# Kernel tuning notes

Measured on AMD Instinct MI355X. Metric: run time of the kernel, lower is better.

## Reference

```python
import jax
import jax.numpy as jnp
from jax import lax


D_MODEL = 1024
BATCH = 8
SEQ = 4096
DEPTH = 2

GRID_W = 64
CTX_LEN = 256
HEAD_DIM = 64
FOURIER_GROUPS = 4
FOURIER_GROUP_DIM = 64
FOURIER_WIDTH = FOURIER_GROUPS * FOURIER_GROUP_DIM
SWA_HEADS = 6
SWA_KV_HEADS = 2
SWA_Q_WIDTH = SWA_HEADS * HEAD_DIM
SWA_KV_WIDTH = SWA_KV_HEADS * HEAD_DIM
WINDOW = 128
BLOCK = 128
MLA_HEADS = 6
MLA_NOPE_DIM = 64
MLA_ROPE_DIM = 32
MLA_V_DIM = 64
MLA_Q_RANK = 256
MLA_KV_RANK = 128
MLA_SCALE = (MLA_NOPE_DIM + MLA_ROPE_DIM) ** -0.5
D_MIX = FOURIER_WIDTH + SWA_Q_WIDTH + MLA_HEADS * MLA_V_DIM
OFF_SWA_Q = FOURIER_WIDTH
OFF_SWA_K = OFF_SWA_Q + SWA_Q_WIDTH
OFF_SWA_V = OFF_SWA_K + SWA_KV_WIDTH
OFF_MLA_CQ = OFF_SWA_V + SWA_KV_WIDTH
OFF_MLA_CKV = OFF_MLA_CQ + MLA_Q_RANK
OFF_MLA_KR = OFF_MLA_CKV + MLA_KV_RANK
D_IN = OFF_MLA_KR + MLA_ROPE_DIM
IN_SPLITS = (OFF_SWA_Q, OFF_SWA_K, OFF_SWA_V, OFF_MLA_CQ, OFF_MLA_CKV, OFF_MLA_KR)
D_FF = 4 * D_MODEL
ROPE_THETA = 10000.0
NORM_EPS = 1e-6
NEG_INF = -1e30


def rms_norm(x, g):
    xf = x.astype(jnp.float32)
    y = xf * lax.rsqrt(jnp.mean(xf * xf, axis=-1, keepdims=True) + NORM_EPS)
    return (y * g.astype(jnp.float32)).astype(x.dtype)


def modulate(h, shift, scale):
    return h * (1 + scale) + shift


def axial_rope_tables(rows, dim):
    r, col = jnp.meshgrid(jnp.arange(rows, dtype=jnp.float32), jnp.arange(GRID_W, dtype=jnp.float32), indexing='ij')
    r = r.reshape(-1)
    col = col.reshape(-1)
    n_freq = dim // 4
    inv_freq = ROPE_THETA ** (-jnp.arange(n_freq, dtype=jnp.float32) / n_freq)
    ang = jnp.concatenate([r[:, None] * inv_freq[None, :], col[:, None] * inv_freq[None, :]], axis=-1)
    return jnp.cos(ang), jnp.sin(ang)


def apply_rope(x, cos, sin):
    half = x.shape[-1] // 2
    xf = x.astype(jnp.float32)
    x1, x2 = xf[..., :half], xf[..., half:]
    c, s = cos[:, None, :], sin[:, None, :]
    return jnp.concatenate([x1 * c - x2 * s, x1 * s + x2 * c], axis=-1).astype(x.dtype)


def fourier_mix(f, w_f):
    B_, S_, _ = f.shape
    fg = f.reshape(B_, S_, FOURIER_GROUPS, FOURIER_GROUP_DIM).astype(jnp.float32)
    spec = jnp.fft.fft2(fg, axes=(1, 3), norm='ortho').real.astype(f.dtype)
    out = jnp.einsum('bsgc,gcd->bsgd', spec, w_f)
    return out.reshape(B_, S_, FOURIER_WIDTH)


def softmax_with_sink(logits, sink_kg):
    sk = jnp.broadcast_to(sink_kg.astype(jnp.float32)[:, :, None, None], logits.shape[:-1] + (1,))
    p = jax.nn.softmax(jnp.concatenate([logits, sk], axis=-1), axis=-1)
    return p[..., :-1]


def swa_latent(q, k, v, k_ctx, v_ctx, sink):
    B_, S_, H, d = q.shape
    G = H // SWA_KV_HEADS
    nb = S_ // BLOCK
    qb = q.reshape(B_, nb, BLOCK, SWA_KV_HEADS, G, d)
    pad = ((0, 0), (BLOCK, BLOCK), (0, 0), (0, 0))
    kp = jnp.pad(k, pad).reshape(B_, nb + 2, BLOCK, SWA_KV_HEADS, d)
    vp = jnp.pad(v, pad).reshape(B_, nb + 2, BLOCK, SWA_KV_HEADS, d)
    kb = jnp.concatenate([kp[:, :-2], kp[:, 1:-1], kp[:, 2:]], axis=2)
    vb = jnp.concatenate([vp[:, :-2], vp[:, 1:-1], vp[:, 2:]], axis=2)
    scale = d ** -0.5
    s_loc = jnp.einsum('bnqkgd,bnjkd->bnkgqj', qb, kb).astype(jnp.float32) * scale
    s_ctx = jnp.einsum('bnqkgd,bckd->bnkgqc', qb, k_ctx).astype(jnp.float32) * scale
    qpos = jnp.arange(nb)[:, None] * BLOCK + jnp.arange(BLOCK)[None, :]
    kpos = jnp.arange(nb)[:, None] * BLOCK - BLOCK + jnp.arange(3 * BLOCK)[None, :]
    rel = kpos[:, None, :] - qpos[:, :, None]
    valid = (jnp.abs(rel) <= WINDOW) & (kpos[:, None, :] >= 0) & (kpos[:, None, :] < S_)
    s_loc = jnp.where(valid[None, :, None, None, :, :], s_loc, NEG_INF)
    p = softmax_with_sink(jnp.concatenate([s_loc, s_ctx], axis=-1), sink.reshape(SWA_KV_HEADS, G)).astype(v.dtype)
    o = (jnp.einsum('bnkgqj,bnjkd->bnqkgd', p[..., :3 * BLOCK], vb)
         + jnp.einsum('bnkgqc,bckd->bnqkgd', p[..., 3 * BLOCK:], v_ctx))
    return o.reshape(B_, S_, H * d)


def swa_context(q, k, v, sink):
    B_, L, H, d = q.shape
    G = H // SWA_KV_HEADS
    qg = q.reshape(B_, L, SWA_KV_HEADS, G, d)
    s = jnp.einsum('bqkgd,bckd->bkgqc', qg, k).astype(jnp.float32) * (d ** -0.5)
    p = softmax_with_sink(s, sink.reshape(SWA_KV_HEADS, G)).astype(v.dtype)
    o = jnp.einsum('bkgqc,bckd->bqkgd', p, v)
    return o.reshape(B_, L, H * d)


def mla_queries(cq, q_norm, w_uq):
    B_, S_, _ = cq.shape
    q = (rms_norm(cq, q_norm) @ w_uq).reshape(B_, S_, MLA_HEADS, MLA_NOPE_DIM + MLA_ROPE_DIM)
    return q[..., :MLA_NOPE_DIM], q[..., MLA_NOPE_DIM:]


def mla_keys_values(ckv, kv_norm, w_ukv):
    B_, S_, _ = ckv.shape
    kv = (rms_norm(ckv, kv_norm) @ w_ukv).reshape(B_, S_, MLA_HEADS, MLA_NOPE_DIM + MLA_V_DIM)
    return kv[..., :MLA_NOPE_DIM], kv[..., MLA_NOPE_DIM:]


def mla_latent(qn, qr, kn, kr, v, kn_c, kr_c, v_c):
    B_, S_, H, _ = qn.shape
    nb = S_ // BLOCK

    def blocks(t):
        return t.reshape(B_, nb, BLOCK, *t.shape[2:]).swapaxes(0, 1)

    def one_block(qs):
        qn_i, qr_i = qs
        s_lat = jnp.einsum('bqhd,bkhd->bhqk', qn_i, kn) + jnp.einsum('bqhr,bkr->bhqk', qr_i, kr)
        s_ctx = jnp.einsum('bqhd,bchd->bhqc', qn_i, kn_c) + jnp.einsum('bqhr,bcr->bhqc', qr_i, kr_c)
        logits = jnp.concatenate([s_lat, s_ctx], axis=-1).astype(jnp.float32) * MLA_SCALE
        p = jax.nn.softmax(logits, axis=-1).astype(v.dtype)
        return (jnp.einsum('bhqk,bkhd->bqhd', p[..., :S_], v)
                + jnp.einsum('bhqc,bchd->bqhd', p[..., S_:], v_c))

    o = lax.map(one_block, (blocks(qn), blocks(qr)))
    return o.swapaxes(0, 1).reshape(B_, S_, H * MLA_V_DIM)


def mla_context(qn, qr, kn, kr, v):
    B_, L, H, _ = qn.shape
    s = jnp.einsum('bqhd,bkhd->bhqk', qn, kn) + jnp.einsum('bqhr,bkr->bhqk', qr, kr)
    p = jax.nn.softmax(s.astype(jnp.float32) * MLA_SCALE, axis=-1).astype(v.dtype)
    return jnp.einsum('bhqk,bkhd->bqhd', p, v).reshape(B_, L, H * MLA_V_DIM)


def squared_relu_mlp(h, w1, w2):
    return jnp.square(jax.nn.relu(h @ w1)) @ w2


def setup_inputs(seed: int = 0) -> dict:
    key = jax.random.key(seed)
    ks = jax.random.split(key, 20)

    def nrm(k, shape, scale):
        return jax.random.normal(k, shape, jnp.float32) * scale

    return {
        'x': nrm(ks[0], (BATCH, SEQ, D_MODEL), 1.0),
        'c': nrm(ks[1], (BATCH, D_MODEL), 1.0),
        'ctx': nrm(ks[2], (BATCH, CTX_LEN, D_MODEL), 1.0),
        'c_ctx': nrm(ks[3], (D_MODEL,), 1.0),
        'w_ada': nrm(ks[4], (DEPTH, D_MODEL, 6 * D_MODEL), 0.5 * D_MODEL ** -0.5),
        'b_ada': nrm(ks[5], (DEPTH, 6 * D_MODEL), 0.02),
        'norm1_g': 1.0 + nrm(ks[6], (DEPTH, D_MODEL), 0.05),
        'norm2_g': 1.0 + nrm(ks[7], (DEPTH, D_MODEL), 0.05),
        'w_in': nrm(ks[8], (DEPTH, D_MODEL, D_IN), D_MODEL ** -0.5),
        'w_fourier': nrm(ks[9], (DEPTH, FOURIER_GROUPS, FOURIER_GROUP_DIM, FOURIER_GROUP_DIM), FOURIER_GROUP_DIM ** -0.5),
        'swa_sink': nrm(ks[10], (DEPTH, SWA_HEADS), 0.5),
        'mla_q_norm': 1.0 + nrm(ks[11], (DEPTH, MLA_Q_RANK), 0.05),
        'w_uq': nrm(ks[12], (DEPTH, MLA_Q_RANK, MLA_HEADS * (MLA_NOPE_DIM + MLA_ROPE_DIM)), MLA_Q_RANK ** -0.5),
        'mla_kv_norm': 1.0 + nrm(ks[13], (DEPTH, MLA_KV_RANK), 0.05),
        'w_ukv': nrm(ks[14], (DEPTH, MLA_KV_RANK, MLA_HEADS * (MLA_NOPE_DIM + MLA_V_DIM)), MLA_KV_RANK ** -0.5),
        'w_out': nrm(ks[15], (DEPTH, D_MIX, D_MODEL), D_MIX ** -0.5),
        'w_mlp1': nrm(ks[16], (DEPTH, D_MODEL, D_FF), D_MODEL ** -0.5),
        'w_mlp2': nrm(ks[17], (DEPTH, D_FF, D_MODEL), D_FF ** -0.5),
        'final_norm_g': 1.0 + nrm(ks[18], (D_MODEL,), 0.05),
    }


def reference(x, c, ctx, c_ctx, w_ada, b_ada, norm1_g, norm2_g, w_in, w_fourier, swa_sink,
              mla_q_norm, w_uq, mla_kv_norm, w_ukv, w_out, w_mlp1, w_mlp2, final_norm_g):
    B_, S_, _ = x.shape
    L = ctx.shape[1]
    rows = S_ // GRID_W
    cos_h, sin_h = axial_rope_tables(rows, HEAD_DIM)
    cos_r, sin_r = axial_rope_tables(rows, MLA_ROPE_DIM)
    silu_c = jax.nn.silu(c)
    silu_cc = jax.nn.silu(c_ctx)[None, :]
    h, hc = x, ctx
    for l in range(DEPTH):
        last = l == DEPTH - 1
        mod = (silu_c @ w_ada[l] + b_ada[l])[:, None, :]
        mod_c = (silu_cc @ w_ada[l] + b_ada[l])[:, None, :]
        sh1, sc1, g1, sh2, sc2, g2 = jnp.split(mod, 6, axis=-1)
        csh1, csc1, cg1, csh2, csc2, cg2 = jnp.split(mod_c, 6, axis=-1)

        u = modulate(rms_norm(h, norm1_g[l]), sh1, sc1) @ w_in[l]
        uc = modulate(rms_norm(hc, norm1_g[l]), csh1, csc1) @ w_in[l]
        f, q, k, v, cq, ckv, kr = jnp.split(u, IN_SPLITS, axis=-1)
        fc, qc, kc, vc, cqc, ckvc, krc = jnp.split(uc, IN_SPLITS, axis=-1)

        q = apply_rope(q.reshape(B_, S_, SWA_HEADS, HEAD_DIM), cos_h, sin_h)
        k = apply_rope(k.reshape(B_, S_, SWA_KV_HEADS, HEAD_DIM), cos_h, sin_h)
        v = v.reshape(B_, S_, SWA_KV_HEADS, HEAD_DIM)
        kc = kc.reshape(B_, L, SWA_KV_HEADS, HEAD_DIM)
        vc = vc.reshape(B_, L, SWA_KV_HEADS, HEAD_DIM)
        swa_out = swa_latent(q, k, v, kc, vc, swa_sink[l])

        qn, qr = mla_queries(cq, mla_q_norm[l], w_uq[l])
        qr = apply_rope(qr, cos_r, sin_r)
        kn, mv = mla_keys_values(ckv, mla_kv_norm[l], w_ukv[l])
        kr = apply_rope(kr[:, :, None, :], cos_r, sin_r)[:, :, 0, :]
        knc, mvc = mla_keys_values(ckvc, mla_kv_norm[l], w_ukv[l])
        mla_out = mla_latent(qn, qr, kn, kr, mv, knc, krc, mvc)

        mix = jnp.concatenate([fourier_mix(f, w_fourier[l]), swa_out, mla_out], axis=-1) @ w_out[l]
        h = h + g1 * mix
        h = h + g2 * squared_relu_mlp(modulate(rms_norm(h, norm2_g[l]), sh2, sc2), w_mlp1[l], w_mlp2[l])

        if not last:
            qc = qc.reshape(B_, L, SWA_HEADS, HEAD_DIM)
            qnc, qrc = mla_queries(cqc, mla_q_norm[l], w_uq[l])
            mix_c = jnp.concatenate([fourier_mix(fc, w_fourier[l]),
                                     swa_context(qc, kc, vc, swa_sink[l]),
                                     mla_context(qnc, qrc, knc, krc, mvc)], axis=-1) @ w_out[l]
            hc = hc + cg1 * mix_c
            hc = hc + cg2 * squared_relu_mlp(modulate(rms_norm(hc, norm2_g[l]), csh2, csc2), w_mlp1[l], w_mlp2[l])
    return rms_norm(h, final_norm_g)
```

## Files before the change

### kernel.hip

```cpp
#include <hip/hip_runtime.h>
#include <hip/hip_cooperative_groups.h>
#include <stdint.h>
#include <stdio.h>
namespace cg = cooperative_groups;
#ifndef MEGA
#define MEGA 1
#endif
#ifndef PROBE_PH
#define PROBE_PH 0
#endif

typedef unsigned short bf16_t;
constexpr int D = 1024, NB = 8, S = 4096, L = 256, DEPTH = 2;
constexpr int ML = NB * S, MC = NB * L, MT = ML + MC;
constexpr int DIN = 1312, DFF = 4096;
constexpr int OFF_Q = 256, OFF_K = 640, OFF_V = 768, OFF_CQ = 896, OFF_CKV = 1152, OFF_KR = 1280;
constexpr int QMW = 576;
constexpr float EPS = 1e-6f;

constexpr size_t MiB = 1u << 20;
constexpr size_t O_MOD = 0, O_TAB = 1 * MiB, O_WF = 3 * MiB, O_HC = 5 * MiB, O_RSSQ = 13 * MiB, O_RSSKV = 14 * MiB + 512 * 1024, O_TW = 15 * MiB + 256 * 1024;
constexpr size_t O_ZF = 16 * MiB, O_YB = 50 * MiB, O_QS = 82 * MiB, O_KS = 108 * MiB, O_VS = 117 * MiB, O_CQ = 126 * MiB, O_CKV = 143 * MiB, O_KR = 152 * MiB,
                 O_QM = 155 * MiB, O_KN = 194 * MiB, O_VM = 220 * MiB, O_HID = 16 * MiB;
constexpr size_t O_WIN_T = 290 * MiB, O_WOUT_T = 297 * MiB, O_W1_T = 301 * MiB, O_W2_T = 317 * MiB, O_WUQ_T = 333 * MiB, O_WUKV_T = 334 * MiB, O_FFTW = 335 * MiB,
                 O_XN = 336 * MiB, O_MIX = 404 * MiB, O_RSSH = 472 * MiB;
constexpr size_t WS_NEED = 477 * MiB;

struct P {
    const float *x, *c, *ctx, *c_ctx, *w_ada, *b_ada, *n1g, *n2g, *w_in, *w_f, *sink, *qn_g, *w_uq, *kvn_g, *w_ukv, *w_out, *w_mlp1, *w_mlp2, *fin_g;
    float* out;
    unsigned char* ws;
};

__device__ __forceinline__ int tidx() { int t = threadIdx.x; asm volatile("" : "+v"(t)); return t; }
__device__ __forceinline__ float shfl_xor_f(float v, int mask) {
    const int lane = tidx() & 63; return __int_as_float(__builtin_amdgcn_ds_bpermute((lane ^ mask) << 2, __float_as_int(v)));
}
__device__ __forceinline__ float bf2f(bf16_t v) { return __uint_as_float(((unsigned)v) << 16); }
__device__ __forceinline__ bf16_t f2bf(float f) { unsigned u = __float_as_uint(f); u += 0x7fffu + ((u >> 16) & 1u); return (bf16_t)(u >> 16); }

__device__ __forceinline__ float* ws_mod(const P& p) { return (float*)(p.ws + O_MOD); }
__device__ __forceinline__ float* ws_cosT(const P& p) { return (float*)(p.ws + O_TAB); }
__device__ __forceinline__ float* ws_sinT(const P& p) { return (float*)(p.ws + O_TAB) + 4096; }
__device__ __forceinline__ float* ws_cosh(const P& p) { return (float*)(p.ws + O_TAB) + 8192; }
__device__ __forceinline__ float* ws_sinh(const P& p) { return ws_cosh(p) + 4096 * 32; }
__device__ __forceinline__ float* ws_cosr(const P& p) { return ws_sinh(p) + 4096 * 32; }
__device__ __forceinline__ float* ws_sinr(const P& p) { return ws_cosr(p) + 4096 * 16; }
__device__ __forceinline__ float* ws_wc(const P& p) { return (float*)(p.ws + O_WF); }
__device__ __forceinline__ float* ws_wsn(const P& p) { return (float*)(p.ws + O_WF) + 2 * 4 * 64 * 64; }
__device__ __forceinline__ float* ws_hc(const P& p) { return (float*)(p.ws + O_HC); }
__device__ __forceinline__ float* ws_rssq(const P& p) { return (float*)(p.ws + O_RSSQ); }
__device__ __forceinline__ float* ws_rsskv(const P& p) { return (float*)(p.ws + O_RSSKV); }
__device__ __forceinline__ float* ws_rssh(const P& p) { return (float*)(p.ws + O_RSSH); }
__device__ __forceinline__ float* ws_gm(const P& p, int l, int which) { return (float*)(p.ws + 475 * MiB) + (size_t)(l * 2 + which) * 9 * 1024; }
__device__ __forceinline__ float* ws_bias2(const P& p, int l) { return (float*)(p.ws + 475 * MiB + 256 * 1024) + (size_t)l * 9 * 4096; }
__device__ __forceinline__ float* ws_bias1(const P& p) { return (float*)(p.ws + 475 * MiB + 768 * 1024); }
__device__ __forceinline__ float* ws_gfin(const P& p) { return (float*)(p.ws + 475 * MiB + 896 * 1024); }
__device__ __forceinline__ bf16_t* ws_zf(const P& p) { return (bf16_t*)(p.ws + O_ZF); }
__device__ __forceinline__ bf16_t* ws_yb(const P& p) { return (bf16_t*)(p.ws + O_YB); }
__device__ __forceinline__ bf16_t* ws_qs(const P& p) { return (bf16_t*)(p.ws + O_QS); }
__device__ __forceinline__ bf16_t* ws_ks(const P& p) { return (bf16_t*)(p.ws + O_KS); }
__device__ __forceinline__ bf16_t* ws_vs(const P& p) { return (bf16_t*)(p.ws + O_VS); }
__device__ __forceinline__ bf16_t* ws_cq(const P& p) { return (bf16_t*)(p.ws + O_CQ); }
__device__ __forceinline__ bf16_t* ws_ckv(const P& p) { return (bf16_t*)(p.ws + O_CKV); }
__device__ __forceinline__ bf16_t* ws_kr(const P& p) { return (bf16_t*)(p.ws + O_KR); }
__device__ __forceinline__ bf16_t* ws_qm(const P& p) { return (bf16_t*)(p.ws + O_QM); }
__device__ __forceinline__ bf16_t* ws_kn(const P& p) { return (bf16_t*)(p.ws + O_KN); }
__device__ __forceinline__ bf16_t* ws_vm(const P& p) { return (bf16_t*)(p.ws + O_VM); }
__device__ __forceinline__ bf16_t* ws_mix(const P& p) { return (bf16_t*)(p.ws + O_MIX); }
__device__ __forceinline__ bf16_t* ws_hid(const P& p) { return (bf16_t*)(p.ws + O_HID); }

__device__ __forceinline__ int modrow(int row) { return row < ML ? (row >> 12) : 8; }
__device__ __forceinline__ const float* hrow_in(const P& p, int l, int row) {
    if (row < ML) return (l == 0 ? p.x : p.out) + (size_t)row * D;
    return (l == 0 ? p.ctx : ws_hc(p)) + (size_t)(row - ML) * D;
}
__device__ __forceinline__ float* hrow_mid(const P& p, int row) {
    if (row < ML) return p.out + (size_t)row * D;
    return ws_hc(p) + (size_t)(row - ML) * D;
}
__device__ __forceinline__ float wave_sum(float v) {
#pragma unroll
    for (int o = 1; o < 64; o <<= 1) v += shfl_xor_f(v, o);
    return v;
}

#define GAS __attribute__((address_space(1)))
#define LAS __attribute__((address_space(3)))
typedef unsigned v4u __attribute__((ext_vector_type(4)));
typedef unsigned v2u __attribute__((ext_vector_type(2)));
typedef float f32x4 __attribute__((ext_vector_type(4)));
typedef float v2u_f __attribute__((ext_vector_type(2)));
#define LDS_WAIT() asm volatile("s_waitcnt lgkmcnt(0)" ::: "memory")
__device__ __forceinline__ unsigned pk2(float lo, float hi) { return (unsigned)f2bf(lo) | ((unsigned)f2bf(hi) << 16); }

constexpr int FAST_THREADS = 512, FAST_LDS = 147456;
constexpr int NIN_PAD = 1792, NUQ_PAD = 768, NUKV = 768;
__device__ __forceinline__ bf16_t* ws_win_t(const P& p, int l) { return (bf16_t*)(p.ws + O_WIN_T) + (size_t)l * NIN_PAD * 1024; }
__device__ __forceinline__ bf16_t* ws_wout_t(const P& p, int l) { return (bf16_t*)(p.ws + O_WOUT_T) + (size_t)l * 1024 * 1024; }
__device__ __forceinline__ bf16_t* ws_w1_t(const P& p, int l) { return (bf16_t*)(p.ws + O_W1_T) + (size_t)l * 4096 * 1024; }
__device__ __forceinline__ bf16_t* ws_w2_t(const P& p, int l) { return (bf16_t*)(p.ws + O_W2_T) + (size_t)l * 1024 * 4096; }
__device__ __forceinline__ bf16_t* ws_wuq_t(const P& p, int l) { return (bf16_t*)(p.ws + O_WUQ_T) + (size_t)l * NUQ_PAD * 256; }
__device__ __forceinline__ bf16_t* ws_wukv_t(const P& p, int l) { return (bf16_t*)(p.ws + O_WUKV_T) + (size_t)l * NUKV * 128; }
__device__ __forceinline__ bf16_t* ws_xn(const P& p) { return (bf16_t*)(p.ws + O_XN); }

namespace pg8 {
#define PG8_LAS __attribute__((address_space(3)))
typedef unsigned short bf16_t;
typedef short bf16x8 __attribute__((ext_vector_type(8)));
typedef float f32x4 __attribute__((ext_vector_type(4)));
typedef unsigned u32x4 __attribute__((ext_vector_type(4)));
constexpr int BM = 256, BK = 64, HALF = 128, HTB = HALF * BK * 2  , STAGE_BYTES = 8 * HTB, NXCD = 8, WGM = 8;

__host__ __device__ __forceinline__ int lds_byte(int r, int c) { const int st = (r >> 4) * 2 + (c >> 5), rr = r & 15, cc = c & 31, ob = rr * 64 + cc * 2; return st * 1024 + (ob ^ (((ob >> 9) & 1) << 5)); }
__host__ __device__ __forceinline__ void stage_rc(int b, int& R, int& C) { const int st = b / 1024, sb = b % 1024, swz = sb ^ (((sb >> 9) & 1) << 5); R = (st >> 1) * 16 + swz / 64; C = (st & 1) * 32 + (swz % 64) / 2; }
__host__ __device__ __forceinline__ int perm32(int rho) { const int n = rho >> 4, i = rho & 15; return 8 * (i >> 2) + 4 * n + (i & 3); }

struct Unit { int pm, pn, ko; };
struct Gemm { const bf16_t* A; const bf16_t* Bt; int M, N, K, ld; int ablk = 0; };

struct StaticOrder {
    int nM, nN, nwg, G, c;
    __host__ __device__ void init(int M, int N, int G_, int c_) { nM = M / BM; nN = N / BM; nwg = nM * nN; G = G_; c = c_; }
    __host__ __device__ bool next(int i, Unit& u) const {
        const long L = (long)i * G + c; if (L >= nwg) return false;
        int wgid = (int)L; { const int q = nwg / NXCD, r = nwg % NXCD, xcd = wgid % NXCD, off = wgid / NXCD; wgid = (xcd < r ? xcd * (q + 1) : r * (q + 1) + (xcd - r) * q) + off; }
        const int nig = WGM * nN, gid = wgid / nig, fm = gid * WGM, gsz = (nM - fm) < WGM ? (nM - fm) : WGM;
        u.pm = fm + ((wgid % nig) % gsz); u.pn = (wgid % nig) / gsz; u.ko = 0; return true;
    }
    __device__ __forceinline__ void a_ready(const Unit&) const {}
    __device__ __forceinline__ void done(const Unit&) const {}
};

__device__ __forceinline__ unsigned cvt_pk_bf16(float lo, float hi) { unsigned r; asm volatile("v_cvt_pk_bf16_f32 %0, %1, %2" : "=v"(r) : "v"(lo), "v"(hi)); return r; }
typedef float f32x2 __attribute__((ext_vector_type(2)));
template <class Epi, class Sched, bool ALIGN_EPI = false, bool SP2 = false>
__device__ __forceinline__ void gemm_phase(PG8_LAS unsigned char* lds, const Gemm g, const Sched& S, const Epi& E) {
    const int tid = tidx(), wid = __builtin_amdgcn_readfirstlane(tid >> 6), lane = tid & 63, wr = wid >> 2, wc = wid & 3, fr = lane & 15, fq = lane >> 4;
    const int K = g.K, nt = K / BK;
    unsigned voffA[2], voffB[2];
#pragma unroll
    for (int i = 0; i < 2; ++i) { int R, C; stage_rc(tid * 16 + i * 8192, R, C); const int Rb = Epi::PERM ? ((R & ~31) + perm32(R & 31)) : R;
        voffA[i] = g.ablk ? (unsigned)(((R >> 4) * (g.ld >> 5) + (C >> 5)) * 512 + (R & 15) * 32 + (C & 31)) * 2u : (unsigned)(R * g.ld + C) * 2u; voffB[i] = (unsigned)(Rb * g.ld + C) * 2u; }
    const size_t kstep = (size_t)(BK * 2);
    const size_t kstepA = g.ablk ? (size_t)2048 : kstep;
    const size_t hstep = (size_t)HALF * g.ld * 2;
    const size_t tstep = 2 * hstep;
    const unsigned ldsw = (unsigned)wid * 1024u;
    const int aoff = lds_byte(wr * 64 + fr, fq * 8), boff = lds_byte(wc * 32 + fr, fq * 8);
#define PG8_SA(b, h) (((b) * 2 + (h)) * HTB)
#define PG8_SB(b, h) ((4 + (b) * 2 + (h)) * HTB)
#define PG8_STAGE(bufoff, gbase, voff) do { _Pragma("unroll") for (int _i = 0; _i < 2; ++_i) \
        __builtin_amdgcn_global_load_lds((const unsigned*)((const char*)(gbase) + (voff)[_i]), (PG8_LAS unsigned*)(lds + (bufoff) + ldsw + _i * 8192), 16, 0, 0); } while (0)
#define PG8_LDA(dst, b, h) do { _Pragma("unroll") for (int m = 0; m < 4; ++m) _Pragma("unroll") for (int k = 0; k < 2; ++k) dst[m][k] = *(const PG8_LAS bf16x8*)(lds + PG8_SA(b, h) + aoff + m * 2048 + k * 1024); } while (0)
#define PG8_LDB(dst, b, h) do { _Pragma("unroll") for (int n = 0; n < 2; ++n) _Pragma("unroll") for (int k = 0; k < 2; ++k) dst[n][k] = *(const PG8_LAS bf16x8*)(lds + PG8_SB(b, h) + boff + n * 2048 + k * 1024); } while (0)
#define PG8_MMA(ai, bj, At, Bt) do { __builtin_amdgcn_s_setprio(1); _Pragma("unroll") for (int k = 0; k < 2; ++k) _Pragma("unroll") for (int m = 0; m < 4; ++m) _Pragma("unroll") for (int n = 0; n < 2; ++n)   \
        acc[ai][bj][m][n] = __builtin_amdgcn_mfma_f32_16x16x32_bf16(Bt[n][k], At[m][k], acc[ai][bj][m][n], 0, 0, 0); __builtin_amdgcn_s_setprio(0); } while (0)
#define PG8_WAIT_V(n) asm volatile("s_waitcnt vmcnt(" #n ")" ::: "memory")
#define PG8_WAIT_L(n) asm volatile("s_waitcnt lgkmcnt(" #n ")" ::: "memory")
#define PG8_BAR __builtin_amdgcn_s_barrier()
#define PG8_SCHED __builtin_amdgcn_sched_barrier(0)
    Unit cur, nxt; int ui = 0;
    if (!S.next(0, cur)) return;
    f32x4 acc[2][2][4][2];
#pragma unroll
    for (int a = 0; a < 2; ++a)
#pragma unroll
        for (int b = 0; b < 2; ++b)
#pragma unroll
            for (int m = 0; m < 4; ++m)
#pragma unroll
                for (int n = 0; n < 2; ++n) acc[a][b][m][n] = (f32x4){0.f, 0.f, 0.f, 0.f};
    bf16x8 At[4][2], B0[2][2], B1[2][2];
    const char* cA = (const char*)g.A + (size_t)cur.pm * tstep + (size_t)cur.ko * (g.ablk ? 32 : 2); const char* cB = (const char*)g.Bt + (size_t)cur.pn * tstep + (size_t)cur.ko * 2;
    S.a_ready(cur);
    if constexpr (SP2) {
        PG8_STAGE(PG8_SB(0, 0), cB, voffB); PG8_STAGE(PG8_SB(0, 1), cB + hstep, voffB); PG8_STAGE(PG8_SA(0, 0), cA, voffA); PG8_STAGE(PG8_SA(0, 1), cA + hstep, voffA);
        if (wr == 1) PG8_BAR;
        PG8_WAIT_V(2); PG8_BAR;
        PG8_STAGE(PG8_SB(1, 0), cB + kstep, voffB); PG8_STAGE(PG8_SA(1, 0), cA + kstepA, voffA); PG8_STAGE(PG8_SB(1, 1), cB + hstep + kstep, voffB);
        PG8_WAIT_V(6); PG8_BAR;
    } else {
        PG8_STAGE(PG8_SB(0, 0), cB, voffB); PG8_STAGE(PG8_SA(0, 0), cA, voffA); PG8_STAGE(PG8_SB(0, 1), cB + hstep, voffB); PG8_STAGE(PG8_SA(0, 1), cA + hstep, voffA);
        if (wr == 1) PG8_BAR;
        PG8_WAIT_V(4); PG8_BAR;
        PG8_STAGE(PG8_SB(1, 0), cB + kstep, voffB); PG8_STAGE(PG8_SA(1, 0), cA + kstepA, voffA); PG8_STAGE(PG8_SB(1, 1), cB + hstep + kstep, voffB);
        PG8_WAIT_V(6); PG8_BAR;
    }
    for (;;) {
        const bool has_next = S.next(ui + 1, nxt);
        const char* nA = has_next ? (const char*)g.A + (size_t)nxt.pm * tstep + (size_t)nxt.ko * (g.ablk ? 32 : 2) : cA; const char* nB = has_next ? (const char*)g.Bt + (size_t)nxt.pn * tstep + (size_t)nxt.ko * 2 : cB;
        for (int t = 0; t < nt; t += 2) {
            const bool last = (t == nt - 2);
            const char* a1 = cA + (size_t)(t + 1) * kstepA;
            const char* a2 = last ? nA : cA + (size_t)(t + 2) * kstepA; const char* b2 = last ? nB : cB + (size_t)(t + 2) * kstep;
            const char* a3 = a2 + kstepA; const char* b3 = b2 + kstep;
            if (last && has_next) S.a_ready(nxt);
            if constexpr (SP2) {
            PG8_LDB(B0, 0, 0); PG8_LDB(B1, 0, 1); PG8_SCHED; PG8_LDA(At, 0, 0); PG8_STAGE(PG8_SA(1, 1), a1 + hstep, voffA);
            PG8_WAIT_V(8); PG8_WAIT_L(0); PG8_BAR; PG8_MMA(0, 0, At, B0); PG8_MMA(0, 1, At, B1); PG8_BAR; PG8_SCHED;
            PG8_LDA(At, 0, 1); PG8_STAGE(PG8_SB(0, 0), b2, voffB); PG8_STAGE(PG8_SB(0, 1), b2 + hstep, voffB); PG8_STAGE(PG8_SA(0, 0), a2, voffA);
            PG8_WAIT_V(8); PG8_WAIT_L(0); PG8_BAR; PG8_MMA(1, 0, At, B0); PG8_MMA(1, 1, At, B1); PG8_BAR; PG8_SCHED;
            PG8_LDB(B0, 1, 0); PG8_LDB(B1, 1, 1); PG8_SCHED; PG8_LDA(At, 1, 0); PG8_STAGE(PG8_SA(0, 1), a2 + hstep, voffA);
            PG8_WAIT_V(8); PG8_WAIT_L(0); PG8_BAR; PG8_MMA(0, 0, At, B0); PG8_MMA(0, 1, At, B1); PG8_BAR; PG8_SCHED;
            PG8_LDA(At, 1, 1); PG8_STAGE(PG8_SB(1, 0), b3, voffB); PG8_STAGE(PG8_SB(1, 1), b3 + hstep, voffB); PG8_STAGE(PG8_SA(1, 0), a3, voffA);
            PG8_WAIT_V(8); PG8_WAIT_L(0); PG8_BAR; PG8_MMA(1, 0, At, B0); PG8_MMA(1, 1, At, B1); PG8_BAR; PG8_SCHED;
            } else {
            PG8_LDB(B0, 0, 0); PG8_SCHED; PG8_LDA(At, 0, 0); PG8_STAGE(PG8_SA(1, 1), a1 + hstep, voffA);
            PG8_WAIT_L(8); PG8_BAR; PG8_WAIT_L(0); PG8_MMA(0, 0, At, B0); PG8_BAR; PG8_SCHED;
            PG8_LDB(B1, 0, 1); PG8_STAGE(PG8_SB(0, 0), b2, voffB);
            PG8_BAR; PG8_WAIT_L(0); PG8_MMA(0, 1, At, B1); PG8_BAR;
            PG8_LDA(At, 0, 1); PG8_STAGE(PG8_SA(0, 0), a2, voffA);
            PG8_BAR; PG8_WAIT_L(0); PG8_MMA(1, 0, At, B0); PG8_BAR; PG8_SCHED;
            PG8_STAGE(PG8_SB(0, 1), b2 + hstep, voffB);
            PG8_WAIT_V(6); PG8_BAR; PG8_MMA(1, 1, At, B1); PG8_BAR;
            PG8_LDB(B0, 1, 0); PG8_SCHED; PG8_LDA(At, 1, 0); PG8_STAGE(PG8_SA(0, 1), a2 + hstep, voffA);
            PG8_WAIT_L(8); PG8_BAR; PG8_WAIT_L(0); PG8_MMA(0, 0, At, B0); PG8_BAR; PG8_SCHED;
            PG8_LDB(B1, 1, 1); PG8_STAGE(PG8_SB(1, 0), b3, voffB);
            PG8_BAR; PG8_WAIT_L(0); PG8_MMA(0, 1, At, B1); PG8_BAR;
            PG8_LDA(At, 1, 1); PG8_STAGE(PG8_SA(1, 0), a3, voffA);
            PG8_BAR; PG8_WAIT_L(0); PG8_MMA(1, 0, At, B0); PG8_BAR; PG8_SCHED;
            PG8_STAGE(PG8_SB(1, 1), b3 + hstep, voffB);
            PG8_WAIT_V(6); PG8_BAR; PG8_MMA(1, 1, At, B1); PG8_BAR;
            }
        }
        if constexpr (ALIGN_EPI) { if (wr == 0) PG8_BAR; }
        if constexpr (!Epi::AFTER_DRAIN) { const int t2_ = tidx(); const int fr_ = t2_ & 15, fq_ = (t2_ & 63) >> 4;
                                           E(acc, cur, wr, wc, fr_, fq_); S.done(cur); }
        if (!has_next) break;
#pragma unroll
        for (int a = 0; a < 2; ++a)
#pragma unroll
            for (int b = 0; b < 2; ++b)
#pragma unroll
                for (int m = 0; m < 4; ++m)
#pragma unroll
                    for (int n = 0; n < 2; ++n) acc[a][b][m][n] = (f32x4){0.f, 0.f, 0.f, 0.f};
        cur = nxt; cA = nA; cB = nB; ++ui;
        if constexpr (ALIGN_EPI) { if (wr == 1) PG8_BAR; }
    }
    PG8_WAIT_V(0);
    if constexpr (!ALIGN_EPI) { if (wr == 0) PG8_BAR; }
    PG8_BAR;
    if constexpr (Epi::AFTER_DRAIN) { E.fused(acc, cur, wr, wc, fr, fq, lds, wid, lane); S.done(cur); }
#undef PG8_SA
#undef PG8_SB
#undef PG8_STAGE
#undef PG8_LDA
#undef PG8_LDB
#undef PG8_MMA
#undef PG8_WAIT_V
#undef PG8_WAIT_L
#undef PG8_BAR
#undef PG8_SCHED
}
}

template <class F>
__device__ __forceinline__ void tr_item(F fn, int K, bf16_t* WT, LAS float* scr, int kb, int nbk, int lane) {
    asm volatile("" : "+v"(lane));
    const int k0 = 64 * kb, n0 = 32 * nbk;
#pragma unroll 4
    for (int i = 0; i < 32; ++i) { const int kk = 2 * i + (lane >> 5); scr[kk * 33 + (lane & 31)] = fn(k0 + kk, n0 + (lane & 31)); }
    LDS_WAIT(); asm volatile("" ::: "memory");
    const int c = lane & 7;
#pragma unroll
    for (int j = 0; j < 4; ++j) { const int n = (lane >> 3) + 8 * j; const LAS float* s = scr + (8 * c) * 33 + n;
        v4u o; o.x = pk2(s[0 * 33], s[1 * 33]); o.y = pk2(s[2 * 33], s[3 * 33]); o.z = pk2(s[4 * 33], s[5 * 33]); o.w = pk2(s[6 * 33], s[7 * 33]);
        *(GAS v4u*)(WT + (size_t)(n0 + n) * K + k0 + 8 * c) = o; }
    LDS_WAIT(); asm volatile("" ::: "memory");
}
__device__ __forceinline__ float win_src(const P& p, int l, int k, int n) {
    const float* w = p.w_in + ((size_t)l * 1024 + k) * DIN;
    if (n < 512) { const int part = n >> 8, g = (n >> 6) & 3, d = n & 63;
        const float* wf = (part ? ws_wsn(p) : ws_wc(p)) + (size_t)(l * 4 + g) * 4096 + d; float a = 0.f;
        for (int c = 0; c < 64; ++c) a += w[g * 64 + c] * wf[c * 64];
        return a; }
    if (n < 1024) { const int pp = n - 512, H = pp >> 6, pos = pp & 63, d = 32 * ((pos >> 2) & 1) + 16 * (pos >> 5) + 4 * ((pos >> 3) & 3) + (pos & 3); return w[OFF_Q + H * 64 + d]; }
    if (n < 1280) { const int pp = n - 1024; return pp < 128 ? w[OFF_V + pp] : w[OFF_CKV + pp - 128]; }
    if (n < 1536) return w[OFF_CQ + n - 1280];
    const int pp = n - 1536; return pp < 32 ? w[OFF_KR + 16 * ((pp >> 2) & 1) + 4 * (pp >> 3) + (pp & 3)] : 0.f;
}
__device__ __forceinline__ float wuq_src(const P& p, int l, int k, int n) {
    int col; if (n < 384) col = (n >> 6) * 96 + (n & 63); else if (n < 576) { const int pp = n - 384, ps = pp & 31; col = (pp >> 5) * 96 + 64 + 16 * ((ps >> 2) & 1) + 4 * (ps >> 3) + (ps & 3); } else return 0.f;
    return p.w_uq[((size_t)l * 256 + k) * QMW + col] * p.qn_g[l * 256 + k];
}
__device__ __forceinline__ float wukv_src(const P& p, int l, int k, int n) {
    int col; if (n < 384) col = (n >> 6) * 128 + (n & 63); else { const int pp = n - 384; col = (pp >> 6) * 128 + 64 + (pp & 63); }
    return p.w_ukv[((size_t)l * 128 + k) * 768 + col] * p.kvn_g[l * 128 + k];
}
__device__ __forceinline__ void fp_weights_in(const P& p, LAS unsigned char* lds, int bid, int nb) {
    const int tid = tidx(), lane = tid & 63, wave = tid >> 6;
    LAS float* scr = (LAS float*)(lds + wave * 16384);
    const int gw = bid * 8 + wave, NGW = nb * 8;
    constexpr int NBL = NIN_PAD / 32, I_IN = 16 * NBL;
#pragma unroll 1
    for (int it = gw; it < 2 * I_IN; it += NGW) {
        const int l = it / I_IN, r = it % I_IN, kb = r / NBL, nbk = r % NBL;
        if (nbk >= 16) { tr_item([&](int k, int n) { return win_src(p, l, k, n); }, 1024, ws_win_t(p, l), scr, kb, nbk, lane); }
        else {
            int ln = lane; asm volatile("" : "+v"(ln));
            const int part = nbk >> 3, g = (nbk >> 1) & 3, k0 = 64 * kb + 32 * (nbk & 1);
            const float* wx = (part ? ws_wsn(p) : ws_wc(p)) + (size_t)(l * 4 + g) * 4096 + ln;
            const float* wsrc = p.w_in + ((size_t)l * 1024 + k0) * DIN + g * 64;
#pragma unroll 4
            for (int i = 0; i < 8; ++i) { const int e = i * 64 + ln, kk = e >> 4, c4 = e & 15; ((LAS f32x4*)scr)[e] = *(const f32x4*)(wsrc + (size_t)kk * DIN + 4 * c4); }
            float wxr[64];
#pragma unroll
            for (int c = 0; c < 64; ++c) wxr[c] = wx[c * 64];
            LDS_WAIT(); asm volatile("" ::: "memory");
            bf16_t* dst = ws_win_t(p, l) + (size_t)(part * 256 + g * 64 + ln) * 1024 + k0;
#pragma unroll 1
            for (int k8 = 0; k8 < 4; ++k8) {
                float a[8];
#pragma unroll
                for (int j = 0; j < 8; ++j) a[j] = 0.f;
#pragma unroll
                for (int j = 0; j < 8; ++j) {
                    float s0 = 0.f, s1 = 0.f, s2 = 0.f, s3 = 0.f;
#pragma unroll
                    for (int c4 = 0; c4 < 16; ++c4) { const f32x4 w4 = ((LAS f32x4*)scr)[(8 * k8 + j) * 16 + c4];
                        asm("v_fmac_f32 %0, %1, %2" : "+v"(s0) : "v"(wxr[4 * c4]), "v"(w4.x)); asm("v_fmac_f32 %0, %1, %2" : "+v"(s1) : "v"(wxr[4 * c4 + 1]), "v"(w4.y));
                        asm("v_fmac_f32 %0, %1, %2" : "+v"(s2) : "v"(wxr[4 * c4 + 2]), "v"(w4.z)); asm("v_fmac_f32 %0, %1, %2" : "+v"(s3) : "v"(wxr[4 * c4 + 3]), "v"(w4.w)); }
                    a[j] = (s0 + s1) + (s2 + s3);
                    __builtin_amdgcn_sched_barrier(0);
                }
                v4u o; o.x = pk2(a[0], a[1]); o.y = pk2(a[2], a[3]); o.z = pk2(a[4], a[5]); o.w = pk2(a[6], a[7]);
                *(v4u*)(dst + 8 * k8) = o;
            }
            LDS_WAIT(); asm volatile("" ::: "memory");
        }
    }
}
__device__ __forceinline__ void fp_weights(const P& p, LAS unsigned char* lds, int bid, int nb) {
    const int tid = tidx(), lane = tid & 63, wave = tid >> 6;
    LAS float* scr = (LAS float*)(lds + wave * 16384);
    const int gw = bid * 8 + wave, NGW = nb * 8;
    constexpr int I_OUT = 16 * 32, I_1 = 16 * 128, I_2 = 64 * 32, I_UQ = 4 * (NUQ_PAD / 32), I_UKV = 2 * (NUKV / 32);
    constexpr int PER_L = I_OUT + I_1 + I_2 + I_UQ + I_UKV;
#pragma unroll 1
    for (int it = gw; it < 2 * PER_L; it += NGW) {
        const int l = it / PER_L; int r = it % PER_L;
        if (r < I_OUT) { const float* W = p.w_out + (size_t)l * 1024 * 1024; tr_item([&](int k, int n) { return W[(size_t)k * 1024 + n]; }, 1024, ws_wout_t(p, l), scr, r / 32, r % 32, lane); continue; } r -= I_OUT;
        if (r < I_1) { const float* W = p.w_mlp1 + (size_t)l * 1024 * DFF; tr_item([&](int k, int n) { return W[(size_t)k * DFF + n]; }, 1024, ws_w1_t(p, l), scr, r / 128, r % 128, lane); continue; } r -= I_1;
        if (r < I_2) { const float* W = p.w_mlp2 + (size_t)l * DFF * 1024; tr_item([&](int k, int n) { return W[(size_t)k * 1024 + n]; }, DFF, ws_w2_t(p, l), scr, r / 32, r % 32, lane); continue; } r -= I_2;
        if (r < I_UQ) { const int nbl = NUQ_PAD / 32; tr_item([&](int k, int n) { return wuq_src(p, l, k, n); }, 256, ws_wuq_t(p, l), scr, r / nbl, r % nbl, lane); continue; } r -= I_UQ;
        { const int nbl = NUKV / 32; tr_item([&](int k, int n) { return wukv_src(p, l, k, n); }, 128, ws_wukv_t(p, l), scr, r / nbl, r % nbl, lane); }
    }
}

__device__ __forceinline__ void fp_tables(const P& p, int bid, int nb) {
    const int gt = bid * FAST_THREADS + tidx(), GT = nb * FAST_THREADS;
    for (int idx = gt; idx < 4096 * 32; idx += GT) {
        const int s = idx >> 5, j = idx & 31;
        const int pos = (j < 16) ? (s >> 6) : (s & 63), f = j & 15;
        const float inv = powf(10000.0f, -(float)f / 16.0f), ang = (float)pos * inv;
        ws_cosh(p)[idx] = cosf(ang); ws_sinh(p)[idx] = sinf(ang);
    }
    for (int idx = gt; idx < 4096 * 16; idx += GT) {
        const int s = idx >> 4, j = idx & 15;
        const int pos = (j < 8) ? (s >> 6) : (s & 63), f = j & 7;
        const float inv = powf(10000.0f, -(float)f / 8.0f), ang = (float)pos * inv;
        ws_cosr(p)[idx] = cosf(ang); ws_sinr(p)[idx] = sinf(ang);
    }
    for (int idx = gt; idx < 2 * 4 * 64 * 64; idx += GT) {
        const int d = idx & 63, c = (idx >> 6) & 63, lg = idx >> 12;
        float ac = 0.f, as = 0.f;
        for (int c2 = 0; c2 < 64; ++c2) {
            float sn, cs; sincospif((float)((c * c2) & 63) * (1.0f / 32.0f), &sn, &cs);
            const float w = p.w_f[(size_t)(lg * 64 + c2) * 64 + d];
            ac += cs * w; as += sn * w;
        }
        ws_wc(p)[idx] = ac; ws_wsn(p)[idx] = as;
    }
}
__device__ __forceinline__ void fp_mods(const P& p, LAS unsigned char* lds, int bid, int nb) {
    const int tid = tidx(), lane = tid & 63, w = tid >> 6;
    LAS float* sc = (LAS float*)lds;
    LAS float* part = (LAS float*)(lds + 36864);
    if (bid >= 192) return;
    for (int i = tid; i < 9 * 1024; i += FAST_THREADS) {
        const int r = i >> 10, k = i & 1023;
        const float v = (r < 8) ? p.c[r * 1024 + k] : p.c_ctx[k];
        sc[i] = v / (1.0f + expf(-v));
    }
    __syncthreads();
    for (int it = bid; it < 192; it += nb) {
        const int l = it / 96, n = (it % 96) * 64 + lane;
        float acc[9];
#pragma unroll
        for (int r = 0; r < 9; ++r) acc[r] = 0.f;
        const float* wp = p.w_ada + ((size_t)l * 1024 + w * 128) * 6144 + n;
#pragma unroll 16
        for (int k = 0; k < 128; ++k) {
            const float wv = wp[(size_t)k * 6144];
#pragma unroll
            for (int r = 0; r < 9; ++r) acc[r] += sc[r * 1024 + w * 128 + k] * wv;
        }
#pragma unroll
        for (int r = 0; r < 9; ++r) part[(w * 9 + r) * 64 + lane] = acc[r];
        __syncthreads();
        for (int i = tid; i < 9 * 64; i += FAST_THREADS) {
            const int r = i >> 6, c = i & 63; float s = 0.f;
#pragma unroll
            for (int ww = 0; ww < 8; ++ww) s += part[(ww * 9 + r) * 64 + c];
            const int nn = (it % 96) * 64 + c;
            ws_mod(p)[(size_t)(l * 9 + r) * 6144 + nn] = s + p.b_ada[l * 6144 + nn];
        }
        __syncthreads();
    }
}


__device__ __forceinline__ void fp_gm(const P& p, int bid, int nb) {
    const int gt = bid * FAST_THREADS + tidx(), GT = nb * FAST_THREADS;
    for (int i = gt; i < 9 * 1024; i += GT) ws_gfin(p)[i] = p.fin_g[i & 1023];
    for (int i = gt; i < 2 * 2 * 9 * 1024; i += GT) {
        const int k = i & 1023, r = (i >> 10) % 9, lw = i / (9 * 1024), l = lw >> 1, which = lw & 1;
        const float g = (which == 0 ? p.n1g : p.n2g)[l * 1024 + k];
        ws_gm(p, l, which)[r * 1024 + k] = g * (1.0f + ws_mod(p)[(size_t)(l * 9 + r) * 6144 + (which == 0 ? 1024 : 4096) + k]);
    }
}
__device__ __forceinline__ void fp_bias(const P& p, int bid, int nb) {
    const int tid = tidx(), lane = tid & 63, gw = bid * 8 + (tid >> 6), NGW = nb * 8;
#pragma unroll 1
    for (int g = 0; g < 3; ++g) {
        const int nit = g < 2 ? 4096 : NIN_PAD, ldd = nit;
        if (gw >= nit) continue;
        const float* sh = g < 2 ? ws_mod(p) + (size_t)(g * 9) * 6144 + 3072 : ws_mod(p) + (size_t)9 * 6144;
        const bf16_t* wbase = g < 2 ? ws_w1_t(p, g) : ws_win_t(p, 1); float* dst = g < 2 ? ws_bias2(p, g) : ws_bias1(p);
        f32x4 s[9][4];
#pragma unroll
        for (int r = 0; r < 9; ++r) { const float* q = sh + (size_t)r * 6144 + 8 * lane; s[r][0] = *(const f32x4*)q; s[r][1] = *(const f32x4*)(q + 4); s[r][2] = *(const f32x4*)(q + 512); s[r][3] = *(const f32x4*)(q + 516); }
#pragma unroll 1
        for (int n = gw; n < nit; n += NGW) {
            const bf16_t* wrow = wbase + (size_t)n * 1024;
            float w[16];
            { const v4u a = ((const v4u*)wrow)[lane], b = ((const v4u*)wrow)[64 + lane];
              const unsigned u[8] = {a.x, a.y, a.z, a.w, b.x, b.y, b.z, b.w};
#pragma unroll
              for (int j = 0; j < 8; ++j) { w[2 * j] = __uint_as_float(u[j] << 16); w[2 * j + 1] = __uint_as_float(u[j] & 0xffff0000u); } }
            float d[9];
#pragma unroll
            for (int r = 0; r < 9; ++r)
                d[r] = (w[0] * s[r][0].x + w[1] * s[r][0].y) + (w[2] * s[r][0].z + w[3] * s[r][0].w) + (w[4] * s[r][1].x + w[5] * s[r][1].y) + (w[6] * s[r][1].z + w[7] * s[r][1].w)
                     + (w[8] * s[r][2].x + w[9] * s[r][2].y) + (w[10] * s[r][2].z + w[11] * s[r][2].w) + (w[12] * s[r][3].x + w[13] * s[r][3].y) + (w[14] * s[r][3].z + w[15] * s[r][3].w);
#pragma unroll
            for (int o = 1; o < 64; o <<= 1) {
                float t[9];
#pragma unroll
                for (int r = 0; r < 9; ++r) t[r] = shfl_xor_f(d[r], o);
#pragma unroll
                for (int r = 0; r < 9; ++r) d[r] += t[r];
            }
            if (lane < 9) { float v = d[0];
#pragma unroll
                for (int r = 1; r < 9; ++r) v = lane == r ? d[r] : v;
                dst[(size_t)lane * ldd + n] = v; }
        }
    }
}

__device__ __forceinline__ void fp_xn(const P& p, int l, int which, int nrows, int bid, int nb) {
    const int tid = tidx(), lane = tid & 63, gw = bid * 8 + (tid >> 6), NGW = nb * 8;
    const float* g = (which == 0 ? p.n1g : p.n2g) + l * 1024;
    for (int row = gw; row < nrows; row += NGW) {
        const float* h = which == 0 ? hrow_in(p, l, row) : hrow_mid(p, row);
        const float* mod = ws_mod(p) + (size_t)(l * 9 + modrow(row)) * 6144 + (which == 0 ? 0 : 3072);
        f32x4 v[4]; float ss = 0.f;
#pragma unroll
        for (int j = 0; j < 4; ++j) { v[j] = ((const f32x4*)h)[lane + 64 * j]; ss += (v[j].x * v[j].x + v[j].y * v[j].y) + (v[j].z * v[j].z + v[j].w * v[j].w); }
        ss = wave_sum(ss);
        const float rstd = 1.0f / sqrtf(ss * (1.0f / 1024.0f) + EPS);
        bf16_t* o = ws_xn(p) + (size_t)row * 1024;
#pragma unroll
        for (int j = 0; j < 4; ++j) {
            const int c = 4 * lane + 256 * j;
            const f32x4 gg = *(const f32x4*)(g + c), sh = *(const f32x4*)(mod + c), sc = *(const f32x4*)(mod + 1024 + c);
            const f32x4 y = (v[j] * rstd * gg) * (sc + 1.0f) + sh;
            v2u w; w.x = pk2(y.x, y.y); w.y = pk2(y.z, y.w);
            *(v2u*)(o + c) = w;
        }
    }
}

__device__ __forceinline__ void st8(bf16_t* dst, const pg8::f32x4 a, const pg8::f32x4 b) {
    v4u w; w.x = pg8::cvt_pk_bf16(a.x, a.y); w.y = pg8::cvt_pk_bf16(a.z, a.w); w.z = pg8::cvt_pk_bf16(b.x, b.y); w.w = pg8::cvt_pk_bf16(b.z, b.w); *(v4u*)dst = w;
}
__device__ __forceinline__ void st8_nt(bf16_t* dst, const pg8::f32x4 a, const pg8::f32x4 b) {
    v4u w; w.x = pg8::cvt_pk_bf16(a.x, a.y); w.y = pg8::cvt_pk_bf16(a.z, a.w); w.z = pg8::cvt_pk_bf16(b.x, b.y); w.w = pg8::cvt_pk_bf16(b.z, b.w); __builtin_nontemporal_store(w, (v4u*)dst);
}
__device__ __forceinline__ float sq4(const pg8::f32x4 v) { return (v.x * v.x + v.y * v.y) + (v.z * v.z + v.w * v.w); }
struct EpiResidA {
    static constexpr bool PERM = true, AFTER_DRAIN = false;
    const float* hin_lat; const float* hin_ctx;
    const float* gm_in; float* hout; const float* gate; const float* gm; bf16_t* XN; float* RSSH;
    __device__ __forceinline__ void operator()(const pg8::f32x4 (&acc)[2][2][4][2], const pg8::Unit& u, int wr, int wc, int fr, int fq) const {
        const int mr = modrow(u.pm * 256), cb = u.pn * 256 + wc * 32 + 8 * fq;
        pg8::f32x4 gg[2][2], gmv[2][2], rgi[2][2];
#pragma unroll
        for (int bj = 0; bj < 2; ++bj)
#pragma unroll
            for (int n = 0; n < 2; ++n) { gg[bj][n] = *(const pg8::f32x4*)(gate + (size_t)mr * 6144 + cb + bj * 128 + n * 4);
                                          gmv[bj][n] = gm ? *(const pg8::f32x4*)(gm + (size_t)mr * 1024 + cb + bj * 128 + n * 4) : (pg8::f32x4){0.f, 0.f, 0.f, 0.f};
                                          if (!hin_lat) { const pg8::f32x4 g_ = *(const pg8::f32x4*)(gm_in + (size_t)mr * 1024 + cb + bj * 128 + n * 4);
                                                          rgi[bj][n] = (pg8::f32x4){1.0f / g_.x, 1.0f / g_.y, 1.0f / g_.z, 1.0f / g_.w}; } }
#pragma unroll
        for (int ai = 0; ai < 2; ++ai)
#pragma unroll
            for (int m = 0; m < 4; ++m) {
                const int row = u.pm * 256 + ai * 128 + wr * 64 + m * 16 + fr;
                float ss = 0.f;
#pragma unroll
                for (int bj = 0; bj < 2; ++bj) {
                    pg8::f32x4 b0, b1;
                    if (hin_lat) { const float* hi = (row < ML ? hin_lat + (size_t)row * 1024 : hin_ctx + (size_t)(row - ML) * 1024) + cb + bj * 128; b0 = *(const pg8::f32x4*)hi; b1 = *(const pg8::f32x4*)(hi + 4); }
                    else { const v4u w = *(const v4u*)(XN + (size_t)row * 1024 + cb + bj * 128);
                           b0 = (pg8::f32x4){__uint_as_float(w.x << 16), __uint_as_float(w.x & 0xffff0000u), __uint_as_float(w.y << 16), __uint_as_float(w.y & 0xffff0000u)} * rgi[bj][0];
                           b1 = (pg8::f32x4){__uint_as_float(w.z << 16), __uint_as_float(w.z & 0xffff0000u), __uint_as_float(w.w << 16), __uint_as_float(w.w & 0xffff0000u)} * rgi[bj][1]; }
                    const pg8::f32x4 h0 = b0 + gg[bj][0] * acc[ai][bj][m][0], h1 = b1 + gg[bj][1] * acc[ai][bj][m][1];
                    ss += sq4(h0) + sq4(h1);
                    if (hout) { float* ho = hout + (size_t)row * 1024 + cb + bj * 128; *(pg8::f32x4*)ho = h0; *(pg8::f32x4*)(ho + 4) = h1; }
                    if (gm) st8(XN + (size_t)row * 1024 + cb + bj * 128, h0 * gmv[bj][0], h1 * gmv[bj][1]);
                }
                ss += shfl_xor_f(ss, 16); ss += shfl_xor_f(ss, 32);
                if (fq == 0) RSSH[(size_t)row * 16 + u.pn * 4 + wc] = ss;
            }
    }
};
__device__ __forceinline__ float rstd16(const float* rssh, int row, int fq) {
    const pg8::f32x4 a = *(const pg8::f32x4*)(rssh + (size_t)row * 16 + 4 * fq);
    float s = (a.x + a.y) + (a.z + a.w);
    s += shfl_xor_f(s, 16); s += shfl_xor_f(s, 32);
    return 1.0f / sqrtf(s * (1.0f / 1024.0f) + EPS);
}
struct EpiMlp1 {
    static constexpr bool PERM = true, AFTER_DRAIN = false;
    bf16_t* O; const float* RSSH; const float* bias;
    __device__ __forceinline__ void operator()(const pg8::f32x4 (&acc)[2][2][4][2], const pg8::Unit& u, int wr, int wc, int fr, int fq) const {
        const int mr = modrow(u.pm * 256), cb = u.pn * 256 + wc * 32 + 8 * fq;
        pg8::f32x4 bv[2][2];
#pragma unroll
        for (int bj = 0; bj < 2; ++bj)
#pragma unroll
            for (int n = 0; n < 2; ++n) bv[bj][n] = *(const pg8::f32x4*)(bias + (size_t)mr * 4096 + cb + bj * 128 + n * 4);
#pragma unroll
        for (int ai = 0; ai < 2; ++ai)
#pragma unroll
            for (int m = 0; m < 4; ++m) {
                const int row = u.pm * 256 + ai * 128 + wr * 64 + m * 16 + fr;
                const float r = rstd16(RSSH, row, fq);
#pragma unroll
                for (int bj = 0; bj < 2; ++bj) {
                    pg8::f32x4 v[2];
#pragma unroll
                    for (int n = 0; n < 2; ++n) { v[n] = acc[ai][bj][m][n] * r + bv[bj][n];
                        v[n].x = fmaxf(v[n].x, 0.f); v[n].y = fmaxf(v[n].y, 0.f); v[n].z = fmaxf(v[n].z, 0.f); v[n].w = fmaxf(v[n].w, 0.f); v[n] = v[n] * v[n]; }
                    st8_nt(O + ((size_t)((row >> 4) * (DFF >> 5) + ((cb + bj * 128) >> 5)) * 512 + (row & 15) * 32 + 8 * fq), v[0], v[1]);
                }
            }
    }
};
struct EpiInproj {
    static constexpr bool PERM = true, AFTER_DRAIN = false;
    bf16_t *ZF, *QS, *KS, *VS, *CQ, *CKV, *KR; float *RSSQ, *RSSKV; const float *cosh, *sinh, *cosr, *sinr; const float* RSSH; const float* bias;
    __device__ __forceinline__ void operator()(const pg8::f32x4 (&acc_in)[2][2][4][2], const pg8::Unit& u, int wr, int wc, int fr, int fq) const {
        const int pn = u.pn, c8 = wc * 32 + 8 * fq;
        pg8::f32x4 bv[2][2];
#pragma unroll
        for (int bj = 0; bj < 2; ++bj)
#pragma unroll
            for (int n = 0; n < 2; ++n) bv[bj][n] = RSSH ? *(const pg8::f32x4*)(bias + (size_t)modrow(u.pm * 256) * NIN_PAD + pn * 256 + c8 + bj * 128 + n * 4) : (pg8::f32x4){0.f, 0.f, 0.f, 0.f};
#pragma unroll
        for (int ai = 0; ai < 2; ++ai)
#pragma unroll
            for (int m = 0; m < 4; ++m) {
                const int row = u.pm * 256 + ai * 128 + wr * 64 + m * 16 + fr;
                const bool lat = row < ML; const int s = row & 4095;
                pg8::f32x4 a[2][2];
#pragma unroll
                for (int bj = 0; bj < 2; ++bj)
#pragma unroll
                    for (int n = 0; n < 2; ++n) a[bj][n] = acc_in[ai][bj][m][n];
                if (RSSH) { const float r = rstd16(RSSH, row, fq);
#pragma unroll
                    for (int bj = 0; bj < 2; ++bj)
#pragma unroll
                        for (int n = 0; n < 2; ++n) a[bj][n] = a[bj][n] * r + bv[bj][n]; }
                if (pn < 2) {
#pragma unroll
                    for (int bj = 0; bj < 2; ++bj) st8(ZF + (size_t)row * 512 + pn * 256 + bj * 128 + c8, a[bj][0], a[bj][1]);
                } else if (pn < 4) {
                    const int e = wc & 1, i0 = 16 * e + 4 * fq;
#pragma unroll
                    for (int bj = 0; bj < 2; ++bj) {
                        const int H = (pn - 2) * 4 + bj * 2 + (wc >> 1);
                        pg8::f32x4 y1 = a[bj][0], y2 = a[bj][1];
                        if (lat) { const pg8::f32x4 c4 = *(const pg8::f32x4*)(cosh + s * 32 + i0), s4 = *(const pg8::f32x4*)(sinh + s * 32 + i0);
                                   const pg8::f32x4 x1 = y1, x2 = y2; y1 = x1 * c4 - x2 * s4; y2 = x1 * s4 + x2 * c4; }
                        if (H < 6) { y1 = y1 * (0.125f * 1.4426950408889634f); y2 = y2 * (0.125f * 1.4426950408889634f);
                                     st8(QS + (size_t)row * 384 + H * 64 + 32 * e + 8 * fq, y1, y2); }
                        else st8(KS + ((size_t)(((row >> 6) * 2 + (H - 6)) * 8 + 4 * e + fq) * 64 + (row & 63)) * 8, y1, y2);
                    }
                } else if (pn == 4) {
                    st8(VS + ((size_t)((((row >> 6) * 2 + (wc >> 1)) * 2 + (wc & 1)) * 64 + (row & 63)) * 4 + fq) * 8, a[0][0], a[0][1]);
                    st8(CKV + (size_t)row * 128 + c8, a[1][0], a[1][1]);
                    float ss = sq4(a[1][0]) + sq4(a[1][1]);
                    ss += shfl_xor_f(ss, 16); ss += shfl_xor_f(ss, 32);
                    if (fq == 0) RSSKV[(size_t)row * 4 + wc] = ss;
                } else if (pn == 5) {
#pragma unroll
                    for (int bj = 0; bj < 2; ++bj) {
                        st8(CQ + (size_t)row * 256 + bj * 128 + c8, a[bj][0], a[bj][1]);
                        float ss = sq4(a[bj][0]) + sq4(a[bj][1]);
                        ss += shfl_xor_f(ss, 16); ss += shfl_xor_f(ss, 32);
                        if (fq == 0) RSSQ[(size_t)row * 8 + bj * 4 + wc] = ss;
                    }
                } else if (wc == 0) {
                    pg8::f32x4 y1 = a[0][0], y2 = a[0][1];
                    if (lat) { const pg8::f32x4 c4 = *(const pg8::f32x4*)(cosr + s * 16 + 4 * fq), s4 = *(const pg8::f32x4*)(sinr + s * 16 + 4 * fq);
                               const pg8::f32x4 x1 = y1, x2 = y2; y1 = x1 * c4 - x2 * s4; y2 = x1 * s4 + x2 * c4; }
                    st8(KR + ((size_t)((row >> 6) * 4 + fq) * 64 + (row & 63)) * 8, y1, y2);
                }
            }
    }
};
struct EpiUpQ {
    static constexpr bool PERM = true, AFTER_DRAIN = false;
    bf16_t* QM; const float* RSSQ; const float *cosr, *sinr;
    __device__ __forceinline__ void operator()(const pg8::f32x4 (&acc)[2][2][4][2], const pg8::Unit& u, int wr, int wc, int fr, int fq) const {
#pragma unroll
        for (int ai = 0; ai < 2; ++ai)
#pragma unroll
            for (int m = 0; m < 4; ++m) {
                const int row = u.pm * 256 + ai * 128 + wr * 64 + m * 16 + fr;
                const bool lat = row < ML; const int s = row & 4095;
                float r; { const v2u_f pa = *(const v2u_f*)(RSSQ + (size_t)row * 8 + 2 * fq); float s_ = pa.x + pa.y; s_ += shfl_xor_f(s_, 16); s_ += shfl_xor_f(s_, 32);
                           r = (0.10206207261596577f * 1.4426950408889634f) / sqrtf(s_ * (1.0f / 256.0f) + EPS); }
#pragma unroll
                for (int bj = 0; bj < 2; ++bj) {
                    const int grp = u.pn * 8 + bj * 4 + wc;
                    if (grp < 18) {
                        pg8::f32x4 y1 = acc[ai][bj][m][0] * r, y2 = acc[ai][bj][m][1] * r;
                        if (grp >= 12 && lat) { const pg8::f32x4 c4 = *(const pg8::f32x4*)(cosr + s * 16 + 4 * fq), s4 = *(const pg8::f32x4*)(sinr + s * 16 + 4 * fq);
                                                const pg8::f32x4 x1 = y1, x2 = y2; y1 = x1 * c4 - x2 * s4; y2 = x1 * s4 + x2 * c4; }
                        st8(QM + (size_t)row * QMW + grp * 32 + 8 * fq, y1, y2);
                    }
                }
            }
    }
};
struct EpiUpKV {
    static constexpr bool PERM = true, AFTER_DRAIN = false;
    bf16_t *KN, *VM; const float* RSSKV;
    __device__ __forceinline__ void operator()(const pg8::f32x4 (&acc)[2][2][4][2], const pg8::Unit& u, int wr, int wc, int fr, int fq) const {
#pragma unroll
        for (int ai = 0; ai < 2; ++ai)
#pragma unroll
            for (int m = 0; m < 4; ++m) {
                const int row = u.pm * 256 + ai * 128 + wr * 64 + m * 16 + fr;
                float r; { float s_ = RSSKV[(size_t)row * 4 + fq]; s_ += shfl_xor_f(s_, 16); s_ += shfl_xor_f(s_, 32); r = 1.0f / sqrtf(s_ * (1.0f / 128.0f) + EPS); }
#pragma unroll
                for (int bj = 0; bj < 2; ++bj) {
                    const int cb = u.pn * 2 + bj, tile = row >> 6, rit = row & 63;
                    bf16_t* dst;
                    if (cb < 3) { const int head = cb * 2 + (wc >> 1), chunk = (wc & 1) * 4 + fq; dst = KN + ((size_t)((tile * 6 + head) * 8 + chunk) * 64 + rit) * 8; }
                    else { const int head = (cb - 3) * 2 + (wc >> 1); dst = VM + ((size_t)(((tile * 6 + head) * 2 + (wc & 1)) * 64 + rit) * 4 + fq) * 8; }
                    st8(dst, acc[ai][bj][m][0] * r, acc[ai][bj][m][1] * r);
                }
            }
    }
};
namespace attn {
using bf16x8 = __attribute__((ext_vector_type(8))) short;
using s16x4  = __attribute__((ext_vector_type(4))) short;
using f32x16 = __attribute__((ext_vector_type(16))) float;
using u32x4  = __attribute__((ext_vector_type(4))) unsigned;
constexpr int NW = 8, QBLK = 32, KVBLK = 64;
constexpr int SHM_V = 16384, SHM_K = 16384, SHM_ATTN = 2 * SHM_V + 2 * SHM_K + NW * 64 * 4;
constexpr float LOG2E = 1.4426950408889634f;
constexpr float THRN = 8.f;
#define KSWZ(row, colB) ((row) * 256 + ((colB) ^ (((row) & 7) << 4)))
#define SBAR() __builtin_amdgcn_sched_barrier(0)
__device__ __forceinline__ int crow(int r, int hi) { return (r & 3) + 8 * (r >> 2) + 4 * hi; }
__device__ __forceinline__ unsigned cvtpk(float lo, float hi) { unsigned r; asm volatile("v_cvt_pk_bf16_f32 %0, %1, %2" : "=v"(r) : "v"(lo), "v"(hi)); return r; }

template <int MODE> struct Cfg;
template <> struct Cfg<0> { static constexpr int KD = 96; static constexpr float SCALE = 0.10206207261596577f; static constexpr int NLOAD = 3; };
template <> struct Cfg<1> { static constexpr int KD = 64; static constexpr float SCALE = 0.125f; static constexpr int NLOAD = 2; };

template <int MODE>
__device__ __forceinline__ void partialSM(f32x16& p0, f32x16& p1, float& m_reg, float& mn, float& alpha) {
  constexpr float SC = Cfg<MODE>::SCALE, C = SC * LOG2E;
  float pmax = p0[0];
#pragma unroll
  for (int r = 1; r < 16; ++r) pmax = fmaxf(pmax, p0[r]);
#pragma unroll
  for (int r = 0; r < 16; ++r) pmax = fmaxf(pmax, p1[r]);
  { auto rr = __builtin_amdgcn_permlane32_swap(__float_as_uint(pmax), __float_as_uint(pmax), false, false);
    pmax = fmaxf(__uint_as_float(rr[0]), __uint_as_float(rr[1])); }
  if (__builtin_expect(__all(pmax - m_reg <= THRN / SC), 1)) { mn = m_reg; alpha = 1.f; }
  else { mn = fmaxf(m_reg, pmax); alpha = __builtin_amdgcn_exp2f((m_reg - mn) * C); m_reg = mn; }
  const float mnC = -mn * C;
#pragma unroll
  for (int r = 0; r < 16; ++r) p0[r] = fmaf(p0[r], C, mnC);
#pragma unroll
  for (int r = 0; r < 16; ++r) p1[r] = fmaf(p1[r], C, mnC);
#pragma unroll
  for (int r = 0; r < 16; ++r) p0[r] = __builtin_amdgcn_exp2f(p0[r]);
}
__device__ __forceinline__ void finishSM(f32x16& p0, f32x16& p1, float alpha, float& l_reg, bf16x8& pa0, bf16x8& pa1, bf16x8& pa2, bf16x8& pa3) {
#pragma unroll
  for (int r = 0; r < 16; ++r) p1[r] = __builtin_amdgcn_exp2f(p1[r]);
  float ps = 0;
#pragma unroll
  for (int r = 0; r < 16; ++r) ps += p0[r];
#pragma unroll
  for (int r = 0; r < 16; ++r) ps += p1[r];
  { auto rr = __builtin_amdgcn_permlane32_swap(__float_as_uint(ps), __float_as_uint(ps), false, false);
    ps = __uint_as_float(rr[0]) + __uint_as_float(rr[1]); }
  l_reg = l_reg * alpha + ps;
#define PK4(P, BASE, OUT) do { unsigned a0 = cvtpk(P[BASE + 0], P[BASE + 1]), a1 = cvtpk(P[BASE + 2], P[BASE + 3]);   \
    unsigned b0 = cvtpk(P[BASE + 4], P[BASE + 5]), b1 = cvtpk(P[BASE + 6], P[BASE + 7]);                              \
    auto r0 = __builtin_amdgcn_permlane32_swap(a0, b0, false, false); auto r1 = __builtin_amdgcn_permlane32_swap(a1, b1, false, false); \
    u32x4 w = {r0[0], r1[0], r0[1], r1[1]}; OUT = *reinterpret_cast<bf16x8*>(&w); } while (0)
  PK4(p0, 0, pa0); PK4(p0, 8, pa1); PK4(p1, 0, pa2); PK4(p1, 8, pa3);
#undef PK4
}
template <int KD>
__device__ __forceinline__ void qkt(f32x16& p0, f32x16& p1, const char* Ks, const bf16x8* qr, int r32, int hi) {
  p0 = f32x16{}; p1 = f32x16{};
#pragma unroll
  for (int d0 = 0; d0 < KD / 16; ++d0) { const int cb = (d0 * 16 + hi * 8) * 2;
    const bf16x8 b0 = *reinterpret_cast<const bf16x8*>(Ks + KSWZ(r32, cb));
    const bf16x8 b1 = *reinterpret_cast<const bf16x8*>(Ks + KSWZ(32 + r32, cb));
    p0 = __builtin_amdgcn_mfma_f32_32x32x16_bf16(b0, qr[d0], p0, 0, 0, 0);
    p1 = __builtin_amdgcn_mfma_f32_32x32x16_bf16(b1, qr[d0], p1, 0, 0, 0); }
}
__device__ __forceinline__ int v_st(int k, int c) { const int kk = (k & ~0xC) | ((k & 4) << 1) | ((k & 8) >> 1); return ((kk >> 3) * 4 + (c >> 5)) * 512 + ((kk & 7) * 32 + (c & 31)) * 2; }
__device__ __forceinline__ int v_rd_base(int lane) { return ((lane & 3) << 3) | (((lane >> 2) & 3) << 6) | (((lane >> 4) & 1) << 5) | (((lane >> 5) & 1) << 8); }
constexpr int v_rd_off(int d0, int ks, int half) { return d0 * 512 + ks * 4096 + half * 2048; }
template <int OFF> __device__ __forceinline__ s16x4 tr_read(int vb) {
  s16x4 r; asm volatile("ds_read_b64_tr_b16 %0, %1 offset:%2" : "=&v"(r) : "v"(vb), "i"(OFF) : "memory"); return r;
}
template <int D0> __device__ __forceinline__ void pv_one(f32x16& od, int vb, bf16x8 pa0, bf16x8 pa1, bf16x8 pa2, bf16x8 pa3) {
  const s16x4 l0 = tr_read<v_rd_off(D0, 0, 0)>(vb), h0 = tr_read<v_rd_off(D0, 0, 1)>(vb), l1 = tr_read<v_rd_off(D0, 1, 0)>(vb), h1 = tr_read<v_rd_off(D0, 1, 1)>(vb);
  const s16x4 l2 = tr_read<v_rd_off(D0, 2, 0)>(vb), h2 = tr_read<v_rd_off(D0, 2, 1)>(vb), l3 = tr_read<v_rd_off(D0, 3, 0)>(vb), h3 = tr_read<v_rd_off(D0, 3, 1)>(vb);
  asm volatile("s_waitcnt lgkmcnt(0)" ::: "memory"); SBAR();
#define PK(L, H) (bf16x8){L[0], L[1], L[2], L[3], H[0], H[1], H[2], H[3]}
  od = __builtin_amdgcn_mfma_f32_32x32x16_bf16(pa0, PK(l0, h0), od, 0, 0, 0);
  od = __builtin_amdgcn_mfma_f32_32x32x16_bf16(pa1, PK(l1, h1), od, 0, 0, 0);
  od = __builtin_amdgcn_mfma_f32_32x32x16_bf16(pa2, PK(l2, h2), od, 0, 0, 0);
  od = __builtin_amdgcn_mfma_f32_32x32x16_bf16(pa3, PK(l3, h3), od, 0, 0, 0);
#undef PK
}
__device__ __forceinline__ void pv_d0(f32x16* o, int vb, bf16x8 pa0, bf16x8 pa1, bf16x8 pa2, bf16x8 pa3) {
  pv_one<0>(o[0], vb, pa0, pa1, pa2, pa3); pv_one<1>(o[1], vb, pa0, pa1, pa2, pa3);
}
__device__ __forceinline__ void swa_mask(f32x16& p0, f32x16& p1, int kbase, int qpos, int hi) {
#pragma unroll
  for (int r = 0; r < 16; ++r) {
    const int k0 = kbase + crow(r, hi) - qpos, k1 = k0 + 32;
    if (k0 > 128 || k0 < -128) p0[r] = -1e30f;
    if (k1 > 128 || k1 < -128) p1[r] = -1e30f;
  }
}

template <int MODE>
__device__ __forceinline__ void attn_unit(const P& p, int l, bool isctx, int b, int h, int q0, char* lds) {
  constexpr int KD = Cfg<MODE>::KD; constexpr float SC = Cfg<MODE>::SCALE, C = SC * LOG2E;
  const int tid = tidx(), wid = tid >> 6, lane = tid & 63, r32 = lane & 31, hi = lane >> 5;
  char* V_lds = lds; char* K_lds = lds + 2 * SHM_V;
  float* wsf = (float*)(lds + 2 * SHM_V + 2 * SHM_K) + wid * 64; float* li_l = wsf; float* al_l = wsf + 32;
  const bf16_t* QM = ws_qm(p); const bf16_t* KN = ws_kn(p); const bf16_t* VM = ws_vm(p); const bf16_t* KR = ws_kr(p);
  const bf16_t* QS = ws_qs(p); const bf16_t* KS = ws_ks(p); const bf16_t* VS = ws_vs(p);
  const int qrow0 = isctx ? ML + b * 256 : b * 4096 + q0;
  const int qrow = qrow0 + wid * QBLK + r32, qpos = q0 + wid * QBLK + r32;
  const int kvh = h / 3;
  int kstart = 0, NT;
  if (MODE == 0) NT = isctx ? 4 : 68;
  else { if (isctx) NT = 4; else { kstart = max(0, q0 - 128); const int kend = min(S, q0 + 384); NT = 4 + (kend - kstart) / 64; } }
  auto tile_row = [&](int t) -> int {
    if (isctx) return ML + b * 256 + t * 64;
    if (MODE == 0) return t < 64 ? b * 4096 + t * 64 : ML + b * 256 + (t - 64) * 64;
    return t < 4 ? ML + b * 256 + t * 64 : b * 4096 + kstart + (t - 4) * 64;
  };
  float m_reg = -1e30f, l_reg = 0; f32x16 o[2] = {}; bf16x8 qr[KD / 16];
  if (MODE == 0) {
    const bf16_t* Qw = QM + (size_t)qrow * QMW + hi * 8;
#pragma unroll
    for (int d0 = 0; d0 < 4; ++d0) qr[d0] = *reinterpret_cast<const bf16x8*>(Qw + h * 64 + d0 * 16);
#pragma unroll
    for (int d0 = 4; d0 < 6; ++d0) qr[d0] = *reinterpret_cast<const bf16x8*>(Qw + 384 + h * 32 + (d0 - 4) * 16);
  } else {
    const bf16_t* Qw = QS + (size_t)qrow * 384 + h * 64 + hi * 8;
#pragma unroll
    for (int d0 = 0; d0 < 4; ++d0) qr[d0] = *reinterpret_cast<const bf16x8*>(Qw + d0 * 16);
  }
  const int srow = tid >> 3, sch = tid & 7, srow2 = (tid & 255) >> 2, sch2 = tid & 3;
  const int kst = KSWZ(srow, sch * 16), kst2 = KSWZ(srow2, (8 + sch2) * 16), vst = v_st(srow, sch * 8);
  const int vb0 = (int)(uintptr_t)V_lds + v_rd_base(lane);
  struct Slot { bf16x8 k, v, k2; } sl_[2];
#define SLOAD(i, t) do { const int rb_ = tile_row(t); \
    if (MODE == 0) { sl_[i].k = *reinterpret_cast<const bf16x8*>(KN + (size_t)(rb_ + srow) * 384 + h * 64 + sch * 8); \
      sl_[i].v = *reinterpret_cast<const bf16x8*>(VM + (size_t)(rb_ + srow) * 384 + h * 64 + sch * 8); \
      sl_[i].k2 = *reinterpret_cast<const bf16x8*>(KR + (size_t)(rb_ + srow2) * 32 + sch2 * 8); } \
    else { sl_[i].k = *reinterpret_cast<const bf16x8*>(KS + (size_t)(rb_ + srow) * 128 + kvh * 64 + sch * 8); \
      sl_[i].v = *reinterpret_cast<const bf16x8*>(VS + (size_t)(rb_ + srow) * 128 + kvh * 64 + sch * 8); } } while (0)
#define SWRITE(bf, i) do { *(bf16x8*)(V_lds + (bf) * SHM_V + vst) = sl_[i].v; *(bf16x8*)(K_lds + (bf) * SHM_K + kst) = sl_[i].k; \
    if (MODE == 0) *(bf16x8*)(K_lds + (bf) * SHM_K + kst2) = sl_[i].k2; } while (0)
#define SWAIT() do { if (MODE == 0) asm volatile("s_waitcnt vmcnt(3)" ::: "memory"); else asm volatile("s_waitcnt vmcnt(2)" ::: "memory"); } while (0)
#define RESC(a) do { if (__any((a) < 1.f)) { if (hi == 0) al_l[r32] = (a); asm volatile("s_waitcnt lgkmcnt(0)" ::: "memory"); \
    _Pragma("unroll") for (int d = 0; d < 2; ++d) _Pragma("unroll") for (int r = 0; r < 16; ++r) o[d][r] *= al_l[crow(r, hi)]; } } while (0)
#define MASK(P0, P1, t) do { if (MODE == 1 && !isctx && (t) >= 4) swa_mask(P0, P1, kstart + ((t) - 4) * 64, qpos, hi); } while (0)
  f32x16 pA0, pA1, pB0, pB1; float mnA, mnB, alA, alB; bf16x8 pa0, pa1, pa2, pa3;
  constexpr int SE = 0, SO = 1;
  SLOAD(SE, 0); asm volatile("s_waitcnt vmcnt(0)" ::: "memory"); SWRITE(0, SE); __syncthreads();
  qkt<KD>(pA0, pA1, K_lds, qr, r32, hi); MASK(pA0, pA1, 0); partialSM<MODE>(pA0, pA1, m_reg, mnA, alA);
  SLOAD(SO, 1); if (2 < NT) SLOAD(SE, 2);
  SWAIT(); SWRITE(1, SO); __syncthreads();
  for (int j = 1; j + 1 < NT; j += 2) {
    SBAR(); qkt<KD>(pB0, pB1, K_lds + SHM_K, qr, r32, hi);
    finishSM(pA0, pA1, alA, l_reg, pa0, pa1, pa2, pa3); SBAR();
    SLOAD(SO, j + 2); SBAR();
    pv_d0(o, vb0, pa0, pa1, pa2, pa3); MASK(pB0, pB1, j); partialSM<MODE>(pB0, pB1, m_reg, mnB, alB);
    __syncthreads(); SWAIT(); SWRITE(0, SE);
    RESC(alB); __syncthreads();
    SBAR(); qkt<KD>(pA0, pA1, K_lds, qr, r32, hi);
    finishSM(pB0, pB1, alB, l_reg, pa0, pa1, pa2, pa3); SBAR();
    if (j + 3 < NT) SLOAD(SE, j + 3); SBAR();
    pv_d0(o, vb0 + SHM_V, pa0, pa1, pa2, pa3); MASK(pA0, pA1, j + 1); partialSM<MODE>(pA0, pA1, m_reg, mnA, alA);
    __syncthreads(); SWAIT(); SWRITE(1, SO);
    RESC(alA); __syncthreads();
  }
  SBAR(); qkt<KD>(pB0, pB1, K_lds + SHM_K, qr, r32, hi);
  finishSM(pA0, pA1, alA, l_reg, pa0, pa1, pa2, pa3); SBAR();
  pv_d0(o, vb0, pa0, pa1, pa2, pa3); MASK(pB0, pB1, NT - 1); partialSM<MODE>(pB0, pB1, m_reg, mnB, alB);
  __syncthreads(); RESC(alB);
  finishSM(pB0, pB1, alB, l_reg, pa0, pa1, pa2, pa3); SBAR();
  pv_d0(o, vb0 + SHM_V, pa0, pa1, pa2, pa3);
  if (MODE == 1) l_reg += __builtin_amdgcn_exp2f(p.sink[l * 6 + h] * LOG2E - m_reg * C);
  if (hi == 0) li_l[r32] = l_reg; asm volatile("s_waitcnt lgkmcnt(0)" ::: "memory");
  float rli[16];
#pragma unroll
  for (int r = 0; r < 16; ++r) rli[r] = __builtin_amdgcn_rcpf(li_l[crow(r, hi)]);
  bf16_t* Ow = ws_mix(p) + (size_t)(qrow0 + wid * QBLK) * 1024 + (MODE == 0 ? 640 : 256) + h * 64;
  { bf16_t* stg = (bf16_t*)(lds + SHM_ATTN) + wid * 2048;
#pragma unroll
    for (int r = 0; r < 16; ++r) { const int orow = crow(r, hi);
#pragma unroll
      for (int d0 = 0; d0 < 2; ++d0) stg[orow * 64 + d0 * 32 + r32] = f2bf(o[d0][r] * rli[r]); }
    asm volatile("s_waitcnt lgkmcnt(0)" ::: "memory");
#pragma unroll
    for (int i = 0; i < 4; ++i) { const int row = i * 8 + (lane >> 3), ch = lane & 7; const u32x4 v = *(const u32x4*)(stg + row * 64 + ch * 8); *(u32x4*)(Ow + (size_t)row * 1024 + ch * 8) = v; }
    asm volatile("s_waitcnt lgkmcnt(0)" ::: "memory"); }
  __syncthreads();
#undef SLOAD
#undef SWRITE
#undef SWAIT
#undef RESC
#undef MASK
}
#undef KSWZ
#undef SBAR
}

__device__ __forceinline__ bf16_t* ws_fwa(const P& p) { return (bf16_t*)(p.ws + O_FFTW); }
__device__ __forceinline__ bf16_t* ws_fwb(const P& p) { return (bf16_t*)(p.ws + O_FFTW + 32768); }
__device__ __forceinline__ bf16_t* ws_fwc(const P& p) { return (bf16_t*)(p.ws + O_FFTW + 65536); }
__device__ __forceinline__ float2* ws_tw(const P& p) { return (float2*)(p.ws + O_TW); }
__device__ __forceinline__ void fp_fftw(const P& p, int bid, int nb) {
    const int gt = bid * FAST_THREADS + tidx(), GT = nb * FAST_THREADS;
    for (int i = gt; i < 4096; i += GT) { float sn, cs; sincospif((float)i * (1.0f / 2048.0f), &sn, &cs); ws_tw(p)[i] = make_float2(cs, sn); }
    for (int i = gt; i < 128 * 128; i += GT) {
        const int m = i >> 7, k = i & 127, pp = m >> 6, s1p = m & 63, part = k >> 6, s1 = k & 63;
        float sn, cs; sincospif((float)((s1 * s1p) & 63) * (1.0f / 32.0f), &sn, &cs);
        const float v = pp == 0 ? (part == 0 ? cs : -sn) : (part == 0 ? -sn : -cs);
        ws_fwa(p)[i] = f2bf(v);
    }
    for (int i = gt; i < 64 * 128; i += GT) {
        const int m = i >> 7, k = i & 127, part = k >> 6, s2 = k & 63;
        float sn, cs; sincospif((float)((s2 * m) & 63) * (1.0f / 32.0f), &sn, &cs);
        ws_fwb(p)[i] = f2bf((part == 0 ? cs : sn) * (1.0f / 512.0f));
    }
    for (int i = gt; i < 256 * 512; i += GT) {
        const int m = i >> 9, k = i & 511, part = k >> 8, s = k & 255;
        float sn, cs; sincospif((float)((s * m) & 255) * (1.0f / 128.0f), &sn, &cs);
        ws_fwc(p)[i] = f2bf((part == 0 ? cs : -sn) * (1.0f / 128.0f));
    }
}
namespace fft {
using attn::bf16x8; using attn::s16x4; using attn::f32x16;
template <class RowFn> __device__ __forceinline__ void ld_rows(bf16x8 (&v)[8], RowFn rowptr, int c) {
    const int tid = tidx();
#pragma unroll
    for (int i = 0; i < 8; ++i) { const int q = tid + 512 * i, k = q >> 5, cc = q & 31; v[i] = *reinterpret_cast<const bf16x8*>(rowptr(c * 128 + k) + cc * 8); }
}
__device__ __forceinline__ void st_tile(char* lds, const bf16x8 (&v)[8]) {
    const int tid = tidx();
#pragma unroll
    for (int i = 0; i < 8; ++i) { const int q = tid + 512 * i, k = q >> 5, cc = q & 31;
        *(bf16x8*)(lds + ((k >> 6) * 2 + (cc >> 4)) * 16384 + attn::v_st(k & 63, (cc & 15) * 8)) = v[i]; }
}
template <int LDW> __device__ __forceinline__ void ld_w(bf16x8 (&wf)[2][8], const bf16_t* W, int t0, int c) {
    const int lane = tidx() & 63, r32 = lane & 31, hi = lane >> 5;
#pragma unroll
    for (int t = 0; t < 2; ++t) { const bf16_t* wp = W + (size_t)(32 * (t0 + t) + r32) * LDW + c * 128 + 8 * hi;
#pragma unroll
        for (int ks = 0; ks < 8; ++ks) wf[t][ks] = *reinterpret_cast<const bf16x8*>(wp + 16 * ks); }
}
__device__ __forceinline__ void rd_tile(bf16x8 (&bfr)[8], char* lds) {
    const int tid = tidx(), w = tid >> 6, lane = tid & 63;
    const int vb = (int)(uintptr_t)lds + attn::v_rd_base(lane) + (w >> 2) * 16384 + (w & 3) * 512;
#define FFT_RD(ks) { const s16x4 lo_ = attn::tr_read<((ks) >> 2) * 32768 + ((ks) & 3) * 4096>(vb), hi_ = attn::tr_read<((ks) >> 2) * 32768 + ((ks) & 3) * 4096 + 2048>(vb); \
                     bfr[ks] = (bf16x8){lo_[0], lo_[1], lo_[2], lo_[3], hi_[0], hi_[1], hi_[2], hi_[3]}; }
    FFT_RD(0) FFT_RD(1) FFT_RD(2) FFT_RD(3) FFT_RD(4) FFT_RD(5) FFT_RD(6) FFT_RD(7)
#undef FFT_RD
    asm volatile("s_waitcnt lgkmcnt(0)" ::: "memory"); __builtin_amdgcn_sched_barrier(0);
}
__device__ __forceinline__ void mac2(f32x16& a0, f32x16& a1, const bf16x8 (&wf)[2][8], const bf16x8 (&bfr)[8]) {
#pragma unroll
    for (int ks = 0; ks < 8; ++ks) a0 = __builtin_amdgcn_mfma_f32_32x32x16_bf16(wf[0][ks], bfr[ks], a0, 0, 0, 0);
#pragma unroll
    for (int ks = 0; ks < 8; ++ks) a1 = __builtin_amdgcn_mfma_f32_32x32x16_bf16(wf[1][ks], bfr[ks], a1, 0, 0, 0);
}
constexpr int TWL = 131072 + 4096;
}
__device__ __forceinline__ void fp_fft_a(const P& p, bool with_ctx, LAS unsigned char* ldsl, int bid, int nb) {
    char* lds = (char*)ldsl;
    const int tid = tidx(), w = tid >> 6, lane = tid & 63, r32 = lane & 31, hi = lane >> 5;
    const bf16_t* ZF = ws_zf(p); bf16_t* YB = ws_yb(p); bf16_t* MIX = ws_mix(p); const float2* TW = ws_tw(p);
    const int nu = 512 + (with_ctx ? 32 : 0);
    constexpr int WL = 65536, STG = 98304;
#pragma unroll
    for (int i = 0; i < 4; ++i) { const int q = tid + 512 * i, row = q >> 4, c = q & 15; *(v4u*)(lds + WL + row * 256 + ((c ^ (row & 15)) << 4)) = *(const v4u*)(ws_fwa(p) + row * 128 + c * 8); }
    auto rowp = [&](int u, int k) -> const bf16_t* {
        if (u < 512) { const int b = u >> 6, s2 = u & 63; return ZF + (size_t)(b * 4096 + 64 * (k & 63) + s2) * 512 + (k >> 6) * 256; }
        const int b = (u - 512) >> 2; return ZF + (size_t)(ML + b * 256 + (k & 255)) * 512 + (k >> 8) * 256; };
    attn::bf16x8 v[8];
    int u = nb - 1 - bid;
    if (u < nu) fft::ld_rows(v, [&](int k) { return rowp(u, k); }, 0);
    for (; u < nu; u += nb) {
        const int un = u + nb;
        attn::bf16x8 bfr[8];
        bf16_t* stg = (bf16_t*)(lds + STG) + w * 2048;
        if (u < 512) {
            const int b = u >> 6, s2 = u & 63;
            float2 twv = make_float2(0.f, 0.f); if (w == 0) twv = TW[s2 * lane];
            attn::f32x16 acc[4];
#pragma unroll
            for (int t = 0; t < 4; ++t) acc[t] = attn::f32x16{};
            __syncthreads();
            fft::st_tile(lds, v); if (w == 0) *(float2*)(lds + fft::TWL + lane * 8) = twv;
            __syncthreads();
            if (un < nu) fft::ld_rows(v, [&](int k) { return rowp(un, k); }, 0);
            fft::rd_tile(bfr, lds);
            const char* wrow = lds + WL + r32 * 256; const int x = r32 & 15;
#pragma unroll
            for (int t = 0; t < 4; ++t)
#pragma unroll
                for (int ks = 0; ks < 8; ++ks) {
                    const attn::bf16x8 wfr = *(const attn::bf16x8*)(wrow + t * 8192 + (((2 * ks + hi) ^ x) << 4));
                    acc[t] = __builtin_amdgcn_mfma_f32_32x32x16_bf16(wfr, bfr[ks], acc[t], 0, 0, 0);
                }
            const char* twb = lds + fft::TWL + hi * 32;
#pragma unroll
            for (int tt = 0; tt < 2; ++tt) {
#pragma unroll
                for (int r = 0; r < 16; ++r) {
                    const float2 cs = *(const float2*)(twb + (32 * tt + attn::crow(r, 0)) * 8);
                    const float yr = acc[tt][r], yi = acc[tt + 2][r];
                    const unsigned pk = pg8::cvt_pk_bf16(yr * cs.x + yi * cs.y, yi * cs.x - yr * cs.y);
                    stg[attn::crow(r, hi) * 64 + r32] = (bf16_t)(pk & 0xffffu); stg[attn::crow(r, hi) * 64 + 32 + r32] = (bf16_t)(pk >> 16);
                }
                asm volatile("s_waitcnt lgkmcnt(0)" ::: "memory");
#pragma unroll
                for (int i = 0; i < 4; ++i) { const int s1p = 32 * tt + i * 8 + (lane >> 3), c8 = lane & 7;
                    const v4u vv = *(const v4u*)(stg + (i * 8 + (lane >> 3)) * 64 + c8 * 8);
                    *(v4u*)(YB + ((size_t)((b * 64 + s1p) * 64 + s2)) * 512 + (c8 >> 2) * 256 + 32 * w + (c8 & 3) * 8) = vv; }
                asm volatile("s_waitcnt lgkmcnt(0)" ::: "memory");
            }
        } else {
            const int b = (u - 512) >> 2, tq = (u - 512) & 3;
            attn::f32x16 acc[2]; acc[0] = attn::f32x16{}; acc[1] = attn::f32x16{};
            attn::bf16x8 wf[2][8];
#pragma unroll 1
            for (int c = 0; c < 4; ++c) {
                __syncthreads(); fft::st_tile(lds, v); __syncthreads();
                fft::ld_w<512>(wf, ws_fwc(p) + (size_t)(64 * tq) * 512, 0, c);
                __builtin_amdgcn_sched_barrier(0);
                if (c < 3) fft::ld_rows(v, [&](int k) { return rowp(u, k); }, c + 1);
                __builtin_amdgcn_sched_barrier(0);
                fft::rd_tile(bfr, lds);
                fft::mac2(acc[0], acc[1], wf, bfr);
            }
#pragma unroll
            for (int t = 0; t < 2; ++t)
#pragma unroll
                for (int r = 0; r < 16; ++r) stg[(32 * t + attn::crow(r, hi)) * 32 + r32] = f2bf(acc[t][r]);
            asm volatile("s_waitcnt lgkmcnt(0)" ::: "memory");
#pragma unroll
            for (int i = 0; i < 4; ++i) { const int rr = i * 16 + (lane >> 2), c4 = lane & 3; const v4u vv = *(const v4u*)(stg + rr * 32 + c4 * 8);
                *(v4u*)(MIX + (size_t)(ML + b * 256 + 64 * tq + rr) * 1024 + 32 * w + c4 * 8) = vv; }
            asm volatile("s_waitcnt lgkmcnt(0)" ::: "memory");
        }
    }
    __syncthreads();
}
__device__ __forceinline__ void fp_fft_b(const P& p, LAS unsigned char* ldsl, int bid, int nb) {
    char* lds = (char*)ldsl;
    const int tid = tidx(), w = tid >> 6, lane = tid & 63, r32 = lane & 31, hi = lane >> 5;
    const bf16_t* YB = ws_yb(p); bf16_t* MIX = ws_mix(p);
    constexpr int WL = 65536, STG = 98304;
#pragma unroll
    for (int i = 0; i < 2; ++i) { const int q = tid + 512 * i, row = q >> 4, c = q & 15; *(v4u*)(lds + WL + row * 256 + ((c ^ (row & 15)) << 4)) = *(const v4u*)(ws_fwb(p) + row * 128 + c * 8); }
    auto rowp = [&](int u, int k) -> const bf16_t* { const int b = u >> 6, s1p = u & 63; return YB + ((size_t)((b * 64 + s1p) * 64 + (k & 63))) * 512 + (k >> 6) * 256; };
    attn::bf16x8 v[8];
    int u = bid;
    if (u < 512) fft::ld_rows(v, [&](int k) { return rowp(u, k); }, 0);
    for (; u < 512; u += nb) {
        const int b = u >> 6, s1p = u & 63, un = u + nb;
        attn::bf16x8 bfr[8];
        attn::f32x16 acc[2]; acc[0] = attn::f32x16{}; acc[1] = attn::f32x16{};
        __syncthreads(); fft::st_tile(lds, v); __syncthreads();
        if (un < 512) fft::ld_rows(v, [&](int k) { return rowp(un, k); }, 0);
        fft::rd_tile(bfr, lds);
        const char* wrow = lds + WL + r32 * 256; const int x = r32 & 15;
#pragma unroll
        for (int t = 0; t < 2; ++t)
#pragma unroll
            for (int ks = 0; ks < 8; ++ks) {
                const attn::bf16x8 wfr = *(const attn::bf16x8*)(wrow + t * 8192 + (((2 * ks + hi) ^ x) << 4));
                acc[t] = __builtin_amdgcn_mfma_f32_32x32x16_bf16(wfr, bfr[ks], acc[t], 0, 0, 0);
            }
        bf16_t* stg = (bf16_t*)(lds + STG) + w * 2048;
#pragma unroll
        for (int t = 0; t < 2; ++t)
#pragma unroll
            for (int r = 0; r < 16; ++r) stg[(32 * t + attn::crow(r, hi)) * 32 + r32] = f2bf(acc[t][r]);
        asm volatile("s_waitcnt lgkmcnt(0)" ::: "memory");
#pragma unroll
        for (int i = 0; i < 4; ++i) { const int rr = i * 16 + (lane >> 2), c4 = lane & 3; const v4u vv = *(const v4u*)(stg + rr * 32 + c4 * 8);
            *(v4u*)(MIX + (size_t)(b * 4096 + s1p + 64 * rr) * 1024 + 32 * w + c4 * 8) = vv; }
        asm volatile("s_waitcnt lgkmcnt(0)" ::: "memory");
    }
    __syncthreads();
}

namespace hta {
using bf16x8 = __attribute__((ext_vector_type(8))) short;
using s16x4  = __attribute__((ext_vector_type(4))) short;
using f32x16 = __attribute__((ext_vector_type(16))) float;
using u32x4  = __attribute__((ext_vector_type(4))) unsigned;
constexpr int NW = 8, QBLK = 32, KVBLK = 64, NSLOT = 3, SLOTV = 8192;
constexpr float LOG2E = 1.4426950408889634f;
template <int MODE> struct Cfg;
template <> struct Cfg<0> { static constexpr int KD = 96; };
template <> struct Cfg<1> { static constexpr int KD = 64; };
template <int KD> struct Lds { static constexpr int SLOTK = KD * 128, K = 0, V = NSLOT * SLOTK, WS = V + NSLOT * SLOTV, OST = WS + NW * 64 * 4, BYTES = OST + NW * 4096; };
__device__ __forceinline__ int crow(int r, int hi) { return (r & 3) + 8 * (r >> 2) + 4 * hi; }
#define SBAR() __builtin_amdgcn_sched_barrier(0)
__device__ __forceinline__ void glds16(const void* gsrc, unsigned lds_dst) { unsigned keep;
  asm volatile("s_mov_b32 %0, m0\n\ts_mov_b32 m0, %2\n\ts_nop 0\n\tglobal_load_lds_dwordx4 %1, off\n\ts_mov_b32 m0, %0" : "=&s"(keep) : "v"(gsrc), "s"(lds_dst) : "memory"); }
__device__ __forceinline__ float max3f(float a, float b, float c) { float r; asm("v_max3_f32 %0, %1, %2, %3" : "=v"(r) : "v"(a), "v"(b), "v"(c)); return r; }
__device__ __forceinline__ float max2f(float a, float b) { float r; asm("v_max_f32_e32 %0, %1, %2" : "=v"(r) : "v"(a), "v"(b)); return r; }
__device__ __forceinline__ float fadd_s(float a, float b) { float r; asm("v_add_f32_e32 %0, %1, %2" : "=v"(r) : "v"(a), "v"(b)); return r; }
__device__ __forceinline__ float fsub_s(float a, float b) { float r; asm("v_sub_f32_e32 %0, %1, %2" : "=v"(r) : "v"(a), "v"(b)); return r; }
typedef float f32x2_t __attribute__((ext_vector_type(2))); typedef __bf16 bf16x2_t __attribute__((ext_vector_type(2)));
__device__ __forceinline__ unsigned cvtpk_s(float lo, float hi) { f32x2_t v = {lo, hi}; bf16x2_t b = __builtin_convertvector(v, bf16x2_t); return __builtin_bit_cast(unsigned, b); }
#define WAIT_BAR(N) asm volatile("s_waitcnt vmcnt(" #N ") lgkmcnt(0)\n\ts_barrier" ::: "memory")
typedef __attribute__((address_space(3))) const char* lds_cptr;
typedef short v4i16_t __attribute__((ext_vector_type(4)));
__device__ __forceinline__ void kload2(bf16x8* kf, lds_cptr kp, int j) { kf[2 * j] = *(const __attribute__((address_space(3))) bf16x8*)(kp + j * 2048); kf[2 * j + 1] = *(const __attribute__((address_space(3))) bf16x8*)(kp + j * 2048 + 512); }
__device__ __forceinline__ s16x4 vtr(lds_cptr p) { return __builtin_bit_cast(s16x4, __builtin_amdgcn_ds_read_tr16_b64_v4i16((__attribute__((address_space(3))) v4i16_t*)p)); }
__device__ __forceinline__ float rowmax(const f32x16& p0, const f32x16& p1) {
  float a = max3f(p0[0], p0[1], p1[0]), b = max3f(p0[2], p0[3], p1[1]); a = max3f(a, p1[2], p1[3]);
#pragma unroll
  for (int r = 4; r < 16; r += 4) { a = max3f(a, p0[r], p0[r + 1]); b = max3f(b, p0[r + 2], p0[r + 3]); a = max3f(a, p1[r], p1[r + 1]); b = max3f(b, p1[r + 2], p1[r + 3]); }
  const float m = max2f(a, b);
  auto rr = __builtin_amdgcn_permlane32_swap(__float_as_uint(m), __float_as_uint(m), false, false);
  return max2f(__uint_as_float(rr[0]), __uint_as_float(rr[1]));
}
__device__ __forceinline__ void pv(f32x16* o, int vb, bf16x8 pa0, bf16x8 pa1, bf16x8 pa2, bf16x8 pa3) {
#pragma unroll
  for (int d0 = 0; d0 < 2; ++d0) { s16x4 lo[4], hi[4];
#pragma unroll
    for (int ks = 0; ks < 4; ++ks) {
      asm volatile("ds_read_b64_tr_b16 %0,%1 offset:%c2" : "=&v"(lo[ks]) : "v"(vb), "i"(d0 * 4096 + ks * 1024) : "memory");
      asm volatile("ds_read_b64_tr_b16 %0,%1 offset:%c2" : "=&v"(hi[ks]) : "v"(vb), "i"(d0 * 4096 + ks * 1024 + 512) : "memory"); }
    asm volatile("s_waitcnt lgkmcnt(0)" ::: "memory"); SBAR();
#define PK(k) (bf16x8){lo[k][0], lo[k][1], lo[k][2], lo[k][3], hi[k][0], hi[k][1], hi[k][2], hi[k][3]}
    o[d0] = __builtin_amdgcn_mfma_f32_32x32x16_bf16(pa0, PK(0), o[d0], 0, 0, 0);
    o[d0] = __builtin_amdgcn_mfma_f32_32x32x16_bf16(pa1, PK(1), o[d0], 0, 0, 0);
    o[d0] = __builtin_amdgcn_mfma_f32_32x32x16_bf16(pa2, PK(2), o[d0], 0, 0, 0);
    o[d0] = __builtin_amdgcn_mfma_f32_32x32x16_bf16(pa3, PK(3), o[d0], 0, 0, 0);
#undef PK
  }
}
__device__ __forceinline__ void wmask(f32x16& p0, f32x16& p1, int kbase, int qpos, int hi) {
  const float NEG = -INFINITY;
#pragma unroll
  for (int r = 0; r < 16; ++r) { const int k0 = kbase + crow(r, hi) - qpos, k1 = k0 + 32;
    if (k0 > 128 || k0 < -128) p0[r] = NEG;
    if (k1 > 128 || k1 < -128) p1[r] = NEG; }
}

template <int MODE, int THRL>
__device__ __forceinline__ void unit(const P& p, int l, bool isctx, int b, int h, int q0, char* shm) {
  constexpr int KD = Cfg<MODE>::KD, NS = KD / 16, SLOTK = Lds<KD>::SLOTK, LDS_K = Lds<KD>::K, LDS_V = Lds<KD>::V, LDS_WS = Lds<KD>::WS, LDS_OST = Lds<KD>::OST;
  const int tid = tidx(), lane = tid & 63, r32 = lane & 31, hi = lane >> 5; const int wid = __builtin_amdgcn_readfirstlane(tid >> 6);
  const int qrow0 = isctx ? ML + b * 256 : b * 4096 + q0;
  const int qrow = qrow0 + wid * QBLK + r32, qpos = q0 + wid * QBLK + r32;
  const int kvh = h / 3;
  int kstart = 0, NT;
  if (MODE == 0) NT = isctx ? 4 : 68;
  else { if (isctx) NT = 4; else { kstart = max(0, q0 - 128); const int kend = min(S, q0 + 384); NT = 4 + (kend - kstart) / 64; } }
#define RB(t) (isctx ? ML + b * 256 + (t) * 64 : (MODE == 0 ? ((t) < 64 ? b * 4096 + (t) * 64 : ML + b * 256 + ((t) - 64) * 64) : ((t) < 4 ? ML + b * 256 + (t) * 64 : b * 4096 + kstart + ((t) - 4) * 64)))
  const unsigned lds0 = (unsigned)(uintptr_t)shm;
  float* wsf = (float*)(shm + LDS_WS) + wid * 64;
  const bf16_t* ksrc = (MODE == 0 ? ws_kn(p) + (size_t)(h * 8 + wid) * 512 : ws_ks(p) + (size_t)(kvh * 8 + wid) * 512) + lane * 8;
  const bf16_t* ksrc2 = ws_kr(p) + (size_t)(wid & 3) * 512 + lane * 8;
  const bf16_t* vsrc = (MODE == 0 ? ws_vm(p) + (size_t)(h * 2 + (wid >> 2)) * 2048 : ws_vs(p) + (size_t)(kvh * 2 + (wid >> 2)) * 2048) + (wid & 3) * 512 + lane * 8;
  constexpr int NH = MODE == 0 ? 6 : 2;
  const unsigned kdst = lds0 + LDS_K + wid * 1024, kdst2 = lds0 + LDS_K + (8 + (wid & 3)) * 1024, vdst = lds0 + LDS_V + wid * 1024;
#define KSL(x) (KD == 96 ? (x) + ((x) >> 1) : (x))
#define DMA_K(t, slot) do { const int tl_ = RB(t) >> 6; glds16(ksrc + (size_t)tl_ * (NH * 8 * 512), (unsigned)__builtin_amdgcn_readfirstlane(kdst + KSL(slot))); \
    if (MODE == 0) glds16(ksrc2 + (size_t)tl_ * (4 * 512), (unsigned)__builtin_amdgcn_readfirstlane(kdst2 + KSL(slot))); } while (0)
#define DMA_V(t, slot) glds16(vsrc + (size_t)(RB(t) >> 6) * (NH * 2 * 2048), (unsigned)__builtin_amdgcn_readfirstlane(vdst + (slot)))
  const int vb0 = (int)(lds0 + LDS_V) + ((lane >> 4) & 1) * 32 + (lane & 3) * 8 + (4 * hi + ((lane & 15) >> 2)) * 64;
  bf16x8 kf[2 * NS];
  const lds_cptr shm3 = (lds_cptr)shm; const lds_cptr kp0 = shm3 + LDS_K + hi * 1024 + r32 * 16; const lds_cptr vp0 = shm3 + LDS_V + ((lane >> 4) & 1) * 32 + (lane & 3) * 8 + (4 * hi + ((lane & 15) >> 2)) * 64;
  DMA_K(0, 0); DMA_V(0, 0); DMA_K(1, SLOTV);
  bf16x8 qr[NS];
  if (MODE == 0) {
    const bf16_t* Qw = ws_qm(p) + (size_t)qrow * QMW + hi * 8;
#pragma unroll
    for (int d0 = 0; d0 < 4; ++d0) qr[d0] = *reinterpret_cast<const bf16x8*>(Qw + h * 64 + d0 * 16);
#pragma unroll
    for (int d0 = 4; d0 < NS; ++d0) qr[d0] = *reinterpret_cast<const bf16x8*>(Qw + 384 + h * 32 + (d0 - 4) * 16);
  } else {
    const bf16_t* Qw = ws_qs(p) + (size_t)qrow * 384 + h * 64 + hi * 8;
#pragma unroll
    for (int d0 = 0; d0 < NS; ++d0) qr[d0] = *reinterpret_cast<const bf16x8*>(Qw + d0 * 16);
  }
  float mhat = 0.f, l_reg = 0.f; f32x16 o[2]; o[0] = f32x16{}; o[1] = f32x16{}; f32x16 negm = f32x16{}; asm volatile("" : "+v"(negm));
#define CMASK(P0, P1, t) do { if (MODE == 1 && !isctx && (t) >= 4) wmask(P0, P1, kstart + ((t) - 4) * 64, qpos, hi); } while (0)
  bool resc = false;
#define START(P0, P1) do { const float rm = rowmax(P0, P1); resc = false; \
    { const float dl = rm; mhat = fadd_s(mhat, dl); \
      _Pragma("unroll") for (int r = 0; r < 16; ++r) { P0[r] = fsub_s(P0[r], dl); P1[r] = fsub_s(P1[r], dl); } \
      _Pragma("unroll") for (int r = 0; r < 16; ++r) negm[r] = -mhat; asm volatile("" : "+v"(negm)); } \
    _Pragma("unroll") for (int r = 0; r < 16; ++r) P0[r] = __builtin_amdgcn_exp2f(P0[r]); } while (0)
#define RESC() do { if (resc) { asm volatile("s_waitcnt lgkmcnt(0)" ::: "memory"); \
      _Pragma("unroll") for (int d_ = 0; d_ < 2; ++d_) _Pragma("unroll") for (int r = 0; r < 16; ++r) o[d_][r] *= wsf[crow(r, hi)]; } } while (0)
  f32x16 pA0, pA1, pB0, pB1;
  int sl_prev = 0, sl_cur = 0, sl_next = SLOTV;
#define ROT() do { sl_prev = sl_cur; sl_cur = sl_next; sl_next = (sl_next == (NSLOT - 1) * SLOTV) ? 0 : sl_next + SLOTV; } while (0)
  DMA_K(2, 2 * SLOTV);
  WAIT_BAR(0);
  { const char* kb = shm + LDS_K + hi * 1024 + r32 * 16;
#pragma unroll
    for (int d0 = 0; d0 < NS; ++d0) {
      const bf16x8 b0 = *reinterpret_cast<const bf16x8*>(kb + d0 * 2048);
      const bf16x8 b1 = *reinterpret_cast<const bf16x8*>(kb + d0 * 2048 + 512);
      if (d0 == 0) { pA0 = __builtin_amdgcn_mfma_f32_32x32x16_bf16(b0, qr[0], negm, 0, 0, 0); pA1 = __builtin_amdgcn_mfma_f32_32x32x16_bf16(b1, qr[0], negm, 0, 0, 0); }
      else { pA0 = __builtin_amdgcn_mfma_f32_32x32x16_bf16(b0, qr[d0], pA0, 0, 0, 0); pA1 = __builtin_amdgcn_mfma_f32_32x32x16_bf16(b1, qr[d0], pA1, 0, 0, 0); } } }
  asm volatile("s_nop 15\n\ts_nop 7" : "+v"(pA0), "+v"(pA1)); CMASK(pA0, pA1, 0);
  START(pA0, pA1);
  _Pragma("unroll") for (int r = 0; r < 16; ++r) pA1[r] = __builtin_amdgcn_exp2f(pA1[r]);
  WAIT_BAR(0);
  DMA_K(3, 0); DMA_V(1, SLOTV);
  ROT();
#pragma unroll
  for (int j = 0; j < NS; ++j) kload2(kf, kp0 + KSL(sl_cur), j);
  if (MODE == 0) WAIT_BAR(3); else WAIT_BAR(2);
  s16x4 vlo[8], vhi[8]; u32x4 pw0, pw1, pw2, pw3;
#define PKW(P, B) cvtpk_s(P[B], P[B + 1])
#define PAF(k) __builtin_bit_cast(bf16x8, pw##k)
#define VFR(i) (bf16x8){vlo[i][0], vlo[i][1], vlo[i][2], vlo[i][3], vhi[i][0], vhi[i][1], vhi[i][2], vhi[i][3]}
#define PIN(x) asm volatile("" : "+v"(x))
#define MX3(a, b, c) __builtin_fmaxf(__builtin_fmaxf((a), (b)), (c))
#define PR(P, i) __builtin_shufflevector(P, P, i, (i) + 1)
#define GAPA(MF, PA, PB, W0, W1, PW) do { MF; s2 += PA; s2 += PB; PIN(s2); W0; W1; PIN(PW); SBAR(); } while (0)
#define GAPA1(MF, PA, W0, W1, PW) do { MF; s2 += PA; PIN(s2); W0; W1; PIN(PW); SBAR(); } while (0)
#define GAPA0(MF) do { MF; SBAR(); } while (0)
#define EX(v) __builtin_amdgcn_exp2f(v)
#define GAPB(MF, X, B) do { MF; X[B] = EX(X[B]); X[B + 1] = EX(X[B + 1]); X[B + 2] = EX(X[B + 2]); X[B + 3] = EX(X[B + 3]); PIN(X); SBAR(); } while (0)
#define VRD(i) do { vlo[i] = vtr(vp_ + (((i) >> 2) * 4096 + ((i) & 3) * 1024)); vhi[i] = vtr(vp_ + (((i) >> 2) * 4096 + ((i) & 3) * 1024 + 512)); } while (0)
#define KRD(G, j) do { if (G) { kload2(kf, kp0 + KSL(sl_next), j); SBAR(); } } while (0)
#define STEP(C0, C1, P0, P1, t, GK, GV, GL) do { SBAR(); \
    const lds_cptr vp_ = vp0 + sl_prev; \
    f32x2_t s2 = PR(P0, 0); \
    if constexpr (NS == 4) { VRD(0); SBAR(); \
    GAPA(C0 = __builtin_amdgcn_mfma_f32_32x32x16_bf16(kf[0], qr[0], negm, 0, 0, 0), PR(P0, 2), PR(P0, 4),     pw0[0] = PKW(P0, 0), pw0[1] = PKW(P0, 2), pw0); \
    VRD(4); SBAR(); GAPA(C1 = __builtin_amdgcn_mfma_f32_32x32x16_bf16(kf[1], qr[0], negm, 0, 0, 0), PR(P0, 6), PR(P0, 8),     pw0[2] = PKW(P0, 4), pw0[3] = PKW(P0, 6), pw0); \
    VRD(1); SBAR(); GAPA(C0 = __builtin_amdgcn_mfma_f32_32x32x16_bf16(kf[2], qr[1], C0, 0, 0, 0),   PR(P0, 10), PR(P0, 12), pw1[0] = PKW(P0, 8), pw1[1] = PKW(P0, 10), pw1); \
    VRD(5); SBAR(); GAPA(C1 = __builtin_amdgcn_mfma_f32_32x32x16_bf16(kf[3], qr[1], C1, 0, 0, 0),   PR(P0, 14), PR(P1, 0),   pw1[2] = PKW(P0, 12), pw1[3] = PKW(P0, 14), pw1); \
    VRD(2); SBAR(); GAPA(C0 = __builtin_amdgcn_mfma_f32_32x32x16_bf16(kf[4], qr[2], C0, 0, 0, 0),   PR(P1, 2), PR(P1, 4),     pw2[0] = PKW(P1, 0), pw2[1] = PKW(P1, 2), pw2); \
    VRD(6); SBAR(); GAPA(C1 = __builtin_amdgcn_mfma_f32_32x32x16_bf16(kf[5], qr[2], C1, 0, 0, 0),   PR(P1, 6), PR(P1, 8),     pw2[2] = PKW(P1, 4), pw2[3] = PKW(P1, 6), pw2); \
    VRD(3); SBAR(); GAPA(C0 = __builtin_amdgcn_mfma_f32_32x32x16_bf16(kf[6], qr[3], C0, 0, 0, 0),   PR(P1, 10), PR(P1, 12), pw3[0] = PKW(P1, 8), pw3[1] = PKW(P1, 10), pw3); \
    VRD(7); SBAR(); GAPA1(C1 = __builtin_amdgcn_mfma_f32_32x32x16_bf16(kf[7], qr[3], C1, 0, 0, 0),   PR(P1, 14),       pw3[2] = PKW(P1, 12), pw3[3] = PKW(P1, 14), pw3); \
    } else { \
    VRD(0); SBAR(); C0 = __builtin_amdgcn_mfma_f32_32x32x16_bf16(kf[0], qr[0], negm, 0, 0, 0); s2 += PR(P0, 2); PIN(s2); pw0[0] = PKW(P0, 0); pw0[1] = PKW(P0, 2); PIN(pw0); SBAR(); \
    VRD(4); SBAR(); C1 = __builtin_amdgcn_mfma_f32_32x32x16_bf16(kf[1], qr[0], negm, 0, 0, 0); s2 += PR(P0, 4); PIN(s2); pw0[2] = PKW(P0, 4); PIN(pw0); SBAR(); \
    C0 = __builtin_amdgcn_mfma_f32_32x32x16_bf16(kf[2], qr[1], C0, 0, 0, 0); s2 += PR(P0, 6); s2 += PR(P0, 8); PIN(s2); pw0[3] = PKW(P0, 6); PIN(pw0); SBAR(); \
    VRD(1); SBAR(); C1 = __builtin_amdgcn_mfma_f32_32x32x16_bf16(kf[3], qr[1], C1, 0, 0, 0); s2 += PR(P0, 10); PIN(s2); pw1[0] = PKW(P0, 8); pw1[1] = PKW(P0, 10); PIN(pw1); SBAR(); \
    VRD(5); SBAR(); C0 = __builtin_amdgcn_mfma_f32_32x32x16_bf16(kf[4], qr[2], C0, 0, 0, 0); s2 += PR(P0, 12); PIN(s2); pw1[2] = PKW(P0, 12); PIN(pw1); SBAR(); \
    C1 = __builtin_amdgcn_mfma_f32_32x32x16_bf16(kf[5], qr[2], C1, 0, 0, 0); s2 += PR(P0, 14); s2 += PR(P1, 0); PIN(s2); pw1[3] = PKW(P0, 14); PIN(pw1); SBAR(); \
    VRD(2); SBAR(); C0 = __builtin_amdgcn_mfma_f32_32x32x16_bf16(kf[6], qr[3], C0, 0, 0, 0); s2 += PR(P1, 2); PIN(s2); pw2[0] = PKW(P1, 0); pw2[1] = PKW(P1, 2); PIN(pw2); SBAR(); \
    VRD(6); SBAR(); C1 = __builtin_amdgcn_mfma_f32_32x32x16_bf16(kf[7], qr[3], C1, 0, 0, 0); s2 += PR(P1, 4); PIN(s2); pw2[2] = PKW(P1, 4); PIN(pw2); SBAR(); \
    C0 = __builtin_amdgcn_mfma_f32_32x32x16_bf16(kf[8], qr[4], C0, 0, 0, 0); s2 += PR(P1, 6); s2 += PR(P1, 8); PIN(s2); pw2[3] = PKW(P1, 6); PIN(pw2); SBAR(); \
    VRD(3); SBAR(); C1 = __builtin_amdgcn_mfma_f32_32x32x16_bf16(kf[9], qr[4], C1, 0, 0, 0); s2 += PR(P1, 10); PIN(s2); pw3[0] = PKW(P1, 8); pw3[1] = PKW(P1, 10); PIN(pw3); SBAR(); \
    VRD(7); SBAR(); C0 = __builtin_amdgcn_mfma_f32_32x32x16_bf16(kf[10], qr[5], C0, 0, 0, 0); s2 += PR(P1, 12); PIN(s2); pw3[2] = PKW(P1, 12); PIN(pw3); SBAR(); \
    C1 = __builtin_amdgcn_mfma_f32_32x32x16_bf16(kf[11], qr[5], C1, 0, 0, 0); s2 += PR(P1, 14); PIN(s2); pw3[3] = PKW(P1, 14); PIN(pw3); SBAR(); \
    } \
    l_reg += s2[0] + s2[1]; \
    if (GK) { DMA_K((t) + 3, sl_cur); } if (GV) { DMA_V((t) + 1, sl_next); } \
    CMASK(C0, C1, t); \
    { float a = MX3(C0[0], C0[1], C1[0]), b_ = MX3(C0[2], C0[3], C1[1]); a = MX3(a, C1[2], C1[3]); \
      _Pragma("unroll") for (int r = 4; r < 16; r += 4) { a = MX3(a, C0[r], C0[r + 1]); b_ = MX3(b_, C0[r + 2], C0[r + 3]); a = MX3(a, C1[r], C1[r + 1]); b_ = MX3(b_, C1[r + 2], C1[r + 3]); } \
      float rm = __builtin_fmaxf(a, b_); { auto rr = __builtin_amdgcn_permlane32_swap(__float_as_uint(rm), __float_as_uint(rm), false, false); rm = __builtin_fmaxf(__uint_as_float(rr[0]), __uint_as_float(rr[1])); } \
      resc = false; \
      if (__builtin_expect(__any(rm > (float)THRL), 0)) { const float dl = __builtin_fmaxf(rm, 0.f); mhat += dl; \
        _Pragma("unroll") for (int r = 0; r < 16; ++r) { C0[r] -= dl; C1[r] -= dl; } \
        _Pragma("unroll") for (int r = 0; r < 16; ++r) negm[r] = -mhat; asm volatile("" : "+v"(negm)); \
        const float f = __builtin_amdgcn_exp2f(-dl); l_reg *= f; if (hi == 0) wsf[r32] = f; resc = true; } } \
    SBAR(); \
    GAPB(o[0] = __builtin_amdgcn_mfma_f32_32x32x16_bf16(PAF(0), VFR(0), o[0], 0, 0, 0), C0, 0); \
    GAPB(o[1] = __builtin_amdgcn_mfma_f32_32x32x16_bf16(PAF(0), VFR(4), o[1], 0, 0, 0), C0, 4); \
    KRD(GL, 0); GAPB(o[0] = __builtin_amdgcn_mfma_f32_32x32x16_bf16(PAF(1), VFR(1), o[0], 0, 0, 0), C0, 8); \
    KRD(GL, 1); GAPB(o[1] = __builtin_amdgcn_mfma_f32_32x32x16_bf16(PAF(1), VFR(5), o[1], 0, 0, 0), C0, 12); \
    KRD(GL, 2); GAPB(o[0] = __builtin_amdgcn_mfma_f32_32x32x16_bf16(PAF(2), VFR(2), o[0], 0, 0, 0), C1, 0); \
    KRD(GL, 3); GAPB(o[1] = __builtin_amdgcn_mfma_f32_32x32x16_bf16(PAF(2), VFR(6), o[1], 0, 0, 0), C1, 4); \
    if constexpr (NS == 6) { KRD(GL, 4); } GAPB(o[0] = __builtin_amdgcn_mfma_f32_32x32x16_bf16(PAF(3), VFR(3), o[0], 0, 0, 0), C1, 8); \
    if constexpr (NS == 6) { KRD(GL, 5); } GAPB(o[1] = __builtin_amdgcn_mfma_f32_32x32x16_bf16(PAF(3), VFR(7), o[1], 0, 0, 0), C1, 12); \
    } while (0)
#define WB_FULL() do { if (MODE == 0) WAIT_BAR(3); else WAIT_BAR(2); } while (0)
  int t = 1;
  for (; t + 5 < NT; t += 2) {
    STEP(pB0, pB1, pA0, pA1, t, true, true, true);     WB_FULL(); RESC(); ROT();
    STEP(pA0, pA1, pB0, pB1, t + 1, true, true, true); WB_FULL(); RESC(); ROT();
  }
#define ENDW(tt) do { if ((tt) + 3 < NT) { WB_FULL(); } else if ((tt) + 2 < NT) { WAIT_BAR(1); } else { WAIT_BAR(0); } } while (0)
  for (; t + 1 < NT; t += 2) {
    STEP(pB0, pB1, pA0, pA1, t, (t + 3 < NT), (t + 1 < NT), (t + 1 < NT));       ENDW(t);     RESC(); ROT();
    STEP(pA0, pA1, pB0, pB1, t + 1, (t + 4 < NT), (t + 2 < NT), (t + 2 < NT));   ENDW(t + 1); RESC(); ROT();
  }
  STEP(pB0, pB1, pA0, pA1, NT - 1, false, false, false); RESC();
  { float sacc = pB0[0] + pB0[1]; _Pragma("unroll") for (int r = 2; r < 16; ++r) sacc += pB0[r]; _Pragma("unroll") for (int r = 0; r < 16; ++r) sacc += pB1[r]; l_reg += sacc;
    pw0 = (u32x4){PKW(pB0, 0), PKW(pB0, 2), PKW(pB0, 4), PKW(pB0, 6)}; pw1 = (u32x4){PKW(pB0, 8), PKW(pB0, 10), PKW(pB0, 12), PKW(pB0, 14)}; pw2 = (u32x4){PKW(pB1, 0), PKW(pB1, 2), PKW(pB1, 4), PKW(pB1, 6)}; pw3 = (u32x4){PKW(pB1, 8), PKW(pB1, 10), PKW(pB1, 12), PKW(pB1, 14)};
    SBAR(); pv(o, vb0 + sl_cur, PAF(0), PAF(1), PAF(2), PAF(3)); }
#undef PKW
#undef PAF
#undef VFR
#undef PIN
#undef MX3
#undef GAPA
#undef GAPA1
#undef PR
#undef GAPA0
#undef GAPB
#undef EX
#undef VRD
#undef KRD
#undef STEP
#undef ENDW
#undef WB_FULL
  { auto rr = __builtin_amdgcn_permlane32_swap(__float_as_uint(l_reg), __float_as_uint(l_reg), false, false); l_reg = __uint_as_float(rr[0]) + __uint_as_float(rr[1]); }
  if (MODE == 1) l_reg += __builtin_amdgcn_exp2f(p.sink[l * 6 + h] * LOG2E - mhat);
  if (hi == 0) wsf[32 + r32] = l_reg; asm volatile("s_waitcnt lgkmcnt(0)" ::: "memory");
  float rli[16];
#pragma unroll
  for (int r = 0; r < 16; ++r) rli[r] = __builtin_amdgcn_rcpf(wsf[32 + crow(r, hi)]);
  bf16_t* Ow = ws_mix(p) + (size_t)(qrow0 + wid * QBLK) * 1024 + (MODE == 0 ? 640 : 256) + h * 64;
  { bf16_t* stg = (bf16_t*)(shm + LDS_OST) + wid * 2048;
#pragma unroll
    for (int r = 0; r < 16; ++r) { const int orow = crow(r, hi);
#pragma unroll
      for (int d0 = 0; d0 < 2; ++d0) stg[orow * 64 + d0 * 32 + r32] = f2bf(o[d0][r] * rli[r]); }
    asm volatile("s_waitcnt lgkmcnt(0)" ::: "memory");
#pragma unroll
    for (int i = 0; i < 4; ++i) { const int row = i * 8 + (lane >> 3), ch = lane & 7; const u32x4 v = *(const u32x4*)(stg + row * 64 + ch * 8); *(u32x4*)(Ow + (size_t)row * 1024 + ch * 8) = v; } }
  asm volatile("s_waitcnt lgkmcnt(0)\n\ts_barrier" ::: "memory");
#undef DMA_K
#undef DMA_V
#undef KSL
#undef RB
#undef CMASK
#undef START
#undef RESC
#undef ROT
}
#undef SBAR
#undef WAIT_BAR
}

__device__ __forceinline__ void fp_attn(const P& p, int l, bool with_ctx, LAS unsigned char* lds, int bid, int nb) {
    const int n_lat = 8 * 6 * 16, n_ctx = with_ctx ? 8 * 6 : 0, per = n_lat + n_ctx;
    const int vcu = (nb % 8 == 0) ? (bid % 8) * (nb / 8) + bid / 8 : bid;
    for (int u = vcu; u < 2 * per; u += nb) {
        const int mode = u / per; int r = u % per;
        bool isctx = false; int b, h, q0;
        if (r < n_lat) { b = r / 96; const int r2 = r % 96; h = r2 / 16; q0 = (r2 % 16) * 256; }
        else { isctx = true; r -= n_lat; b = r / 6; h = r % 6; q0 = 0; }
        if (mode == 0) hta::unit<0, 8>(p, l, isctx, b, h, q0, (char*)lds);
        else hta::unit<1, 8>(p, l, isctx, b, h, q0, (char*)lds);
    }
}


__device__ __forceinline__ void fp_final(const P& p, int bid, int nb) {
    const int lane = tidx() & 63, gw = bid * 8 + (tidx() >> 6), nw = nb * 8;
    for (int row = gw; row < ML; row += nw) {
        const float pr = lane < 16 ? ws_rssh(p)[(size_t)row * 16 + lane] : 0.f;
        const float r = 1.0f / sqrtf(wave_sum(pr) * (1.0f / 1024.0f) + EPS);
        const v4u* x = (const v4u*)(ws_xn(p) + (size_t)row * 1024); f32x4* o = (f32x4*)(p.out + (size_t)row * D);
#pragma unroll
        for (int j = 0; j < 2; ++j) { const v4u w = x[lane + 64 * j];
            __builtin_nontemporal_store((f32x4){__uint_as_float(w.x << 16), __uint_as_float(w.x & 0xffff0000u), __uint_as_float(w.y << 16), __uint_as_float(w.y & 0xffff0000u)} * r, o + 2 * (lane + 64 * j));
            __builtin_nontemporal_store((f32x4){__uint_as_float(w.z << 16), __uint_as_float(w.z & 0xffff0000u), __uint_as_float(w.w << 16), __uint_as_float(w.w & 0xffff0000u)} * r, o + 2 * (lane + 64 * j) + 1); }
    }
}


struct CtxSplitOrder {
    int G, c;
    __device__ __forceinline__ bool next(int i, pg8::Unit& u) const { const int v = i * G + c; if (v >= 256) return false; const int t = v & 31, ks = v >> 5; u.pm = ML / 256 + (t >> 2); u.pn = t & 3; u.ko = ks * 512; return true; }
    __device__ __forceinline__ void a_ready(const pg8::Unit&) const {}
    __device__ __forceinline__ void done(const pg8::Unit&) const {}
};
struct EpiSlab {
    static constexpr bool PERM = true, AFTER_DRAIN = false;
    float* slab;
    __device__ __forceinline__ void operator()(const pg8::f32x4 (&acc)[2][2][4][2], const pg8::Unit& u, int wr, int wc, int fr, int fq) const {
        float* base = slab + (size_t)(u.ko >> 9) * MC * 1024 + u.pn * 256 + wc * 32 + 8 * fq;
#pragma unroll
        for (int ai = 0; ai < 2; ++ai)
#pragma unroll
            for (int m = 0; m < 4; ++m) {
                float* o = base + (size_t)(u.pm * 256 - ML + ai * 128 + wr * 64 + m * 16 + fr) * 1024;
#pragma unroll
                for (int bj = 0; bj < 2; ++bj) { *(pg8::f32x4*)(o + bj * 128) = acc[ai][bj][m][0]; *(pg8::f32x4*)(o + bj * 128 + 4) = acc[ai][bj][m][1]; }
            }
    }
};
__device__ __forceinline__ void fp_ctx_finalize(const P& p, int bid, int nb) {
    const int tid = tidx(), lane = tid & 63, gw = bid * 8 + (tid >> 6), NGW = nb * 8;
    const float* slab = (const float*)(p.ws + O_MIX);
    const float* gate = ws_mod(p) + (size_t)8 * 6144 + 5120; const float* gm = ws_gm(p, 1, 0) + 8 * 1024; const float* gmi = ws_gm(p, 0, 1) + 8 * 1024;
    for (int r = gw; r < MC; r += NGW) {
        bf16_t* xr = ws_xn(p) + (size_t)(ML + r) * 1024; float ss = 0.f;
#pragma unroll
        for (int j = 0; j < 4; ++j) {
            const int c = 4 * lane + 256 * j;
            f32x4 s = *(const f32x4*)(slab + (size_t)r * 1024 + c);
#pragma unroll
            for (int ks = 1; ks < 8; ++ks) s += *(const f32x4*)(slab + ((size_t)ks * MC + r) * 1024 + c);
            const v2u w_ = *(const v2u*)(xr + c); const f32x4 gi = *(const f32x4*)(gmi + c);
            const f32x4 ho = (f32x4){__uint_as_float(w_.x << 16) / gi.x, __uint_as_float(w_.x & 0xffff0000u) / gi.y, __uint_as_float(w_.y << 16) / gi.z, __uint_as_float(w_.y & 0xffff0000u) / gi.w};
            const f32x4 hn = ho + *(const f32x4*)(gate + c) * s;
            ss += (hn.x * hn.x + hn.y * hn.y) + (hn.z * hn.z + hn.w * hn.w);
            const f32x4 y = hn * *(const f32x4*)(gm + c);
            v2u w; w.x = pk2(y.x, y.y); w.y = pk2(y.z, y.w); *(v2u*)(xr + c) = w;
        }
        ss = wave_sum(ss);
        if (lane < 16) ws_rssh(p)[(size_t)(ML + r) * 16 + lane] = lane == 0 ? ss : 0.f;
    }
}
__device__ __forceinline__ void run_fast(const P& p_arg, int l, int ph, LAS unsigned char* lds, int bid, int nb) {
#if MEGA && defined(__HIP_DEVICE_COMPILE__)
    const __attribute__((address_space(4))) P* kp = (const __attribute__((address_space(4))) P*)__builtin_amdgcn_kernarg_segment_ptr();
    asm volatile("" : "+s"(kp));
    const P p = *kp;
#else
    const P& p = p_arg;
#endif
    const bool last = (l == DEPTH - 1);
    const int nrows = last ? ML : MT;
    switch (ph) {
        case 100: fp_mods(p, lds, bid, nb); fp_tables(p, bid, nb); fp_fftw(p, bid, nb); fp_weights(p, lds, bid, nb); break;
        case 112: fp_weights_in(p, lds, bid, nb); fp_gm(p, bid, nb); break;
        case 114: fp_bias(p, bid, nb); break;
        case 113: fp_final(p, bid, nb); break;
        case 110: fp_fft_a(p, !last, lds, bid, nb); break;
        case 111: fp_fft_b(p, lds, bid, nb); break;
        case 101: fp_xn(p, l, 0, MT, bid, nb); break;
        case 102: { pg8::Gemm g{ws_xn(p), ws_win_t(p, l), MT, NIN_PAD, 1024, 1024, 0}; pg8::StaticOrder S; S.init(MT, NIN_PAD, nb, bid);
                    EpiInproj E{ws_zf(p), ws_qs(p), ws_ks(p), ws_vs(p), ws_cq(p), ws_ckv(p), ws_kr(p), ws_rssq(p), ws_rsskv(p), ws_cosh(p), ws_sinh(p), ws_cosr(p), ws_sinr(p),
                                l == 0 ? nullptr : ws_rssh(p), ws_bias1(p)};
                    pg8::gemm_phase<EpiInproj, pg8::StaticOrder, true, true>(lds, g, S, E); } break;
        case 108: { pg8::Gemm g{ws_cq(p), ws_wuq_t(p, l), nrows, NUQ_PAD, 256, 256, 0}; pg8::StaticOrder S; S.init(nrows, NUQ_PAD, nb, bid);
                    EpiUpQ E{ws_qm(p), ws_rssq(p), ws_cosr(p), ws_sinr(p)}; pg8::gemm_phase<EpiUpQ, pg8::StaticOrder, true, true>(lds, g, S, E); } break;
        case 109: { pg8::Gemm g{ws_ckv(p), ws_wukv_t(p, l), MT, NUKV, 128, 128, 0}; pg8::StaticOrder S; S.init(MT, NUKV, nb, bid);
                    EpiUpKV E{ws_kn(p), ws_vm(p), ws_rsskv(p)}; pg8::gemm_phase<EpiUpKV, pg8::StaticOrder, true, true>(lds, g, S, E); } break;
        case 107: fp_attn(p, l, !last, lds, bid, nb); break;
        case 103: { pg8::Gemm g{ws_mix(p), ws_wout_t(p, l), nrows, 1024, 1024, 1024, 0}; pg8::StaticOrder S; S.init(nrows, 1024, nb, bid);
                    EpiResidA E{l == 0 ? p.x : nullptr, p.ctx, ws_gm(p, 1, 0), nullptr, ws_mod(p) + (size_t)(l * 9) * 6144 + 2048, ws_gm(p, l, 1), ws_xn(p), ws_rssh(p)};
                    pg8::gemm_phase<EpiResidA, pg8::StaticOrder, true, true>(lds, g, S, E); } break;
        case 104: fp_xn(p, l, 1, nrows, bid, nb); break;
        case 105: { pg8::Gemm g{ws_xn(p), ws_w1_t(p, l), nrows, DFF, 1024, 1024, 0}; pg8::StaticOrder S; S.init(nrows, DFF, nb, bid);
                    EpiMlp1 E{ws_hid(p), ws_rssh(p), ws_bias2(p, l)}; pg8::gemm_phase<EpiMlp1, pg8::StaticOrder, true, true>(lds, g, S, E); } break;
        case 106: { const int mrows = ML;
                    pg8::Gemm g{ws_hid(p), ws_w2_t(p, l), mrows, 1024, DFF, DFF, 1}; pg8::StaticOrder S; S.init(mrows, 1024, nb, bid);
                    EpiResidA E{nullptr, nullptr, ws_gm(p, l, 1), nullptr, ws_mod(p) + (size_t)(l * 9) * 6144 + 5120, last ? ws_gfin(p) : ws_gm(p, 1, 0), ws_xn(p), ws_rssh(p)};
                    pg8::gemm_phase<EpiResidA, pg8::StaticOrder, true, true>(lds, g, S, E); } break;
        case 117: { pg8::Gemm g{ws_hid(p), ws_w2_t(p, 0), MT, 1024, 512, DFF, 1}; CtxSplitOrder S{nb, bid};
                    EpiSlab E{(float*)(p.ws + O_MIX)}; pg8::gemm_phase<EpiSlab, CtxSplitOrder, true, true>(lds, g, S, E); } break;
        case 118: fp_ctx_finalize(p, bid, nb); break;
    }
}
typedef GAS unsigned gu32;
#define RLX_AGENT __ATOMIC_RELAXED, __HIP_MEMORY_SCOPE_AGENT
#define XB_TMO      128
#define XB_XCNT(j)  (256  + 64 * (j))
#define XB_XSUB(j)  (1280 + 64 * (j))
#define XB_XGEN(j)  (2304 + 64 * (j))
#define XB_TOP      3328
#define XB_TOPGEN   3392
#define XCD_BAR_WORDS 3456
#define XB_SPIN_CAP (1u << 18)

__device__ __forceinline__ unsigned xb_ld(unsigned* p)              { return __hip_atomic_load(p, __ATOMIC_RELAXED, __HIP_MEMORY_SCOPE_AGENT); }
__device__ __forceinline__ unsigned xb_add(unsigned* p, unsigned v) { return __hip_atomic_fetch_add(p, v, __ATOMIC_RELAXED, __HIP_MEMORY_SCOPE_AGENT); }
__device__ __forceinline__ unsigned xb_xcc_id() { return (unsigned)__builtin_amdgcn_s_getreg((3 << 11) | 20) & 0xFu; }
#define XB_SPIN(cond, bar) do { unsigned _sp = 0; while (cond) { __builtin_amdgcn_s_sleep(1); \
    if ((++_sp & 255u) == 0u) { if (xb_ld(&(bar)[XB_TMO])) break; if (_sp > XB_SPIN_CAP) { atomicAdd(&(bar)[XB_TMO], 1u); break; } } } } while (0)

struct XcdBarrier {
    unsigned* bar; unsigned x;
    volatile LAS unsigned* st;
};

__device__ __forceinline__ XcdBarrier xcd_barrier_post(unsigned* bar, volatile LAS unsigned* st) {
    XcdBarrier b; b.bar = bar; b.x = xb_xcc_id(); b.st = st;
    if (threadIdx.x == 0) (void)xb_add(&bar[XB_XCNT(b.x)], 1u);
    return b;
}
__device__ __forceinline__ void xcd_barrier_complete(unsigned* bar, unsigned x, unsigned& nloc, unsigned& nx) {
    const unsigned G = gridDim.x * gridDim.y * gridDim.z;
    unsigned sum, cnt, mine, sp = 0u;
    for (;;) {
        sum = 0u; cnt = 0u; mine = 0u;
#pragma unroll
        for (unsigned j = 0; j < 16; ++j) { const unsigned c = xb_ld(&bar[XB_XCNT(j)]); sum += c; cnt += (c > 0u) ? 1u : 0u; mine = (j == x) ? c : mine; }
        if (sum == G) break;
        __builtin_amdgcn_s_sleep(1);
        if ((++sp & 255u) == 0u) { if (xb_ld(&bar[XB_TMO])) break; if (sp > XB_SPIN_CAP) { atomicAdd(&bar[XB_TMO], 1u); break; } }
    }
    nloc = mine > 0u ? mine : 1u; nx = cnt > 0u ? cnt : 1u;
}

__device__ __forceinline__ void xcd_barrier(const XcdBarrier& b) {
    asm volatile("s_waitcnt vmcnt(0)" ::: "memory");
    __syncthreads();
    if (threadIdx.x == 0) {
        unsigned* bar = b.bar;
        __builtin_amdgcn_s_waitcnt(0);
        unsigned nloc = b.st[0], nx = b.st[1];
        if (nloc == 0u) { xcd_barrier_complete(bar, b.x, nloc, nx); b.st[0] = nloc; b.st[1] = nx; }
        const unsigned old = xb_add(&bar[XB_XSUB(b.x)], 1u);
        const unsigned gen = old / nloc;
        if (old + 1u == (gen + 1u) * nloc) {
            __builtin_amdgcn_fence(__ATOMIC_RELEASE, "agent");
            asm volatile("s_waitcnt vmcnt(0)" ::: "memory");
            const unsigned og = xb_add(&bar[XB_TOP], 1u);
            const unsigned tg = og / nx;
            if (og + 1u == (tg + 1u) * nx) xb_add(&bar[XB_TOPGEN], 1u);
            else XB_SPIN(xb_ld(&bar[XB_TOPGEN]) == tg, bar);
            __builtin_amdgcn_fence(__ATOMIC_ACQUIRE, "agent");
            xb_add(&bar[XB_XGEN(b.x)], 1u);
            asm volatile("s_waitcnt vmcnt(0)" ::: "memory");
        } else {
            XB_SPIN(xb_ld(&bar[XB_XGEN(b.x)]) == gen, bar);
            __builtin_amdgcn_fence(__ATOMIC_ACQUIRE, "agent");
            asm volatile("s_waitcnt vmcnt(0)" ::: "memory");
        }
    }
    __syncthreads();
}

#if MEGA
constexpr size_t O_CTL = 476 * MiB; constexpr size_t CTL_BYTES = 65536;
constexpr int LDS_MISC_OFF = 131072 + 320;
__device__ __forceinline__ void gsync(LAS unsigned char* lds) {
#if defined(__HIP_DEVICE_COMPILE__)
    const __attribute__((address_space(4))) P* kp = (const __attribute__((address_space(4))) P*)__builtin_amdgcn_kernarg_segment_ptr();
    asm volatile("" : "+s"(kp));
    XcdBarrier b; b.bar = (unsigned*)(kp->ws + O_CTL); b.x = xb_xcc_id(); b.st = (volatile LAS unsigned*)(lds + LDS_MISC_OFF) + 8;
    xcd_barrier(b);
#endif
}
__global__ void __launch_bounds__(FAST_THREADS, 2) mega_kernel(P p) {
    extern __shared__ __attribute__((aligned(16))) unsigned char lds_raw[];
    LAS unsigned char* lds = (LAS unsigned char*)lds_raw;
    cg::grid_group grid = cg::this_grid();
    const int bid = blockIdx.x, nb = gridDim.x;
    volatile LAS unsigned* MISC = (volatile LAS unsigned*)(lds + LDS_MISC_OFF);
    if (threadIdx.x < 32) MISC[threadIdx.x] = 0u;
    __syncthreads();
    (void)xcd_barrier_post((unsigned*)(p.ws + O_CTL), MISC + 8);
#define PH(l, ph) do { run_fast(p, l, ph, lds, bid, nb); if (PROBE_PH == (ph)) { gsync(lds); run_fast(p, l, ph, lds, bid, nb); } } while (0)
#define GSYNC() gsync(lds)
    if (nb == 0x7fffffff) grid.sync();
    PH(0, 100); GSYNC();
    PH(0, 112); PH(0, 101); GSYNC();
#pragma unroll 1
    for (int l = 0; l < DEPTH; ++l) {
        PH(l, 102); GSYNC();
        PH(l, 108); PH(l, 109); PH(l, 110); if (l == 0) PH(l, 114); GSYNC();
        PH(l, 107); PH(l, 111); GSYNC();
        PH(l, 103); GSYNC();
        PH(l, 105); GSYNC();
        PH(l, 106); if (l == 0) PH(l, 117); GSYNC();
        if (l == 0) { PH(l, 118); GSYNC(); }
    }
    PH(0, 113);
}
#else
template <int PH> __global__ void __launch_bounds__(FAST_THREADS, 2) k_fast(P p, int l) {
    extern __shared__ __attribute__((aligned(16))) unsigned char lds_raw[];
    run_fast(p, l, PH, (LAS unsigned char*)lds_raw, blockIdx.x, gridDim.x);
}
#endif

extern "C" void kernel_launch(void* const* d_in, const int* in_sizes, int n_in, void* d_out, int out_size, void* d_ws, size_t ws_size, hipStream_t stream) {
    if (n_in != 19 || ws_size < WS_NEED) { fprintf(stderr, "kernel_launch: unexpected n_in %d / ws_size %zu\n", n_in, ws_size); return; }
    P p{};
    p.x = (const float*)d_in[0]; p.c = (const float*)d_in[1]; p.ctx = (const float*)d_in[2]; p.c_ctx = (const float*)d_in[3];
    p.w_ada = (const float*)d_in[4]; p.b_ada = (const float*)d_in[5]; p.n1g = (const float*)d_in[6]; p.n2g = (const float*)d_in[7];
    p.w_in = (const float*)d_in[8]; p.w_f = (const float*)d_in[9]; p.sink = (const float*)d_in[10]; p.qn_g = (const float*)d_in[11];
    p.w_uq = (const float*)d_in[12]; p.kvn_g = (const float*)d_in[13]; p.w_ukv = (const float*)d_in[14]; p.w_out = (const float*)d_in[15];
    p.w_mlp1 = (const float*)d_in[16]; p.w_mlp2 = (const float*)d_in[17]; p.fin_g = (const float*)d_in[18];
    p.out = (float*)d_out; p.ws = (unsigned char*)d_ws;
#if MEGA
    static int grid_blocks = 0;
    if (!grid_blocks) {
        if (hipFuncSetAttribute((const void*)mega_kernel, hipFuncAttributeMaxDynamicSharedMemorySize, FAST_LDS) != hipSuccess) { fprintf(stderr, "hipFuncSetAttribute failed\n"); return; }
        int dev = 0, cus = 0, per_cu = 0;
        hipGetDevice(&dev);
        hipDeviceGetAttribute(&cus, hipDeviceAttributeMultiprocessorCount, dev);
        hipOccupancyMaxActiveBlocksPerMultiprocessor(&per_cu, mega_kernel, FAST_THREADS, FAST_LDS);
        if (per_cu < 1) { fprintf(stderr, "occupancy query says %d blocks per CU\n", per_cu); return; }
        grid_blocks = cus;
    }
    if (hipMemsetAsync((char*)d_ws + O_CTL, 0, CTL_BYTES, stream) != hipSuccess) { fprintf(stderr, "hipMemsetAsync failed\n"); return; }
    void* args[] = {&p};
    hipError_t e = hipLaunchCooperativeKernel((void*)mega_kernel, dim3(grid_blocks), dim3(FAST_THREADS), args, FAST_LDS, stream);
    if (e != hipSuccess) fprintf(stderr, "cooperative launch failed: %s (grid %d)\n", hipGetErrorString(e), grid_blocks);
#else
    static int init = 0;
    if (!init) {
#define SETA(PH) if (hipFuncSetAttribute((const void*)k_fast<PH>, hipFuncAttributeMaxDynamicSharedMemorySize, FAST_LDS) != hipSuccess) { fprintf(stderr, "hipFuncSetAttribute failed\n"); return; }
        SETA(100) SETA(101) SETA(102) SETA(103) SETA(104) SETA(105) SETA(106) SETA(107) SETA(108) SETA(109) SETA(110) SETA(111) SETA(112) SETA(113) SETA(114) SETA(117) SETA(118)
        init = 1; }
    const int GF = 256;
#define FAST(l, ph) k_fast<ph><<<GF, FAST_THREADS, FAST_LDS, stream>>>(p, l)
    FAST(0, 100); FAST(0, 112);
    for (int l = 0; l < DEPTH; ++l) {
        if (l == 0) FAST(l, 101); FAST(l, 102); FAST(l, 108); FAST(l, 109); FAST(l, 110); if (l == 0) FAST(l, 114); FAST(l, 107); FAST(l, 111);
        FAST(l, 103); FAST(l, 105); FAST(l, 106); if (l == 0) { FAST(l, 117); FAST(l, 118); }
    }
    FAST(0, 113);
#endif
}
```

Baseline: 2.481 ms.

## Batch epilogue loads, hand-roll global_load_lds, flatten cross-XCD barrier, specialize residual epilogue

Several changes land together. The GEMM staging now issues global_load_lds through inline asm with an explicit M0 setup, and explicit waitcnts are added after each epilogue. The residual, MLP1, in-projection and up-Q epilogues hoist and batch their rstd, rope-table and residual loads ahead of the math, and the residual epilogue is templated on its input type with a new phase 119 for layer 0. The two-level cross-XCD barrier is replaced by one where every XCD leader bumps its own generation counter and all blocks poll every active XCD's counter, dropping the top-level serialization at the cost of more polling traffic. The SWA window mask is also skipped for tiles that lie fully inside the window.

```diff
diff --git a/kernel.hip b/kernel.hip
--- a/kernel.hip
+++ b/kernel.hip
@@ -134,6 +134,10 @@
 
 __device__ __forceinline__ unsigned cvt_pk_bf16(float lo, float hi) { unsigned r; asm volatile("v_cvt_pk_bf16_f32 %0, %1, %2" : "=v"(r) : "v"(lo), "v"(hi)); return r; }
 typedef float f32x2 __attribute__((ext_vector_type(2)));
+__device__ __forceinline__ void glds_piece(const char* sbase, unsigned voff, unsigned lds_dst) {
+    unsigned keep;
+    asm volatile("s_mov_b32 %0, m0\n\ts_mov_b32 m0, %3\n\ts_nop 0\n\tglobal_load_lds_dwordx4 %1, %2\n\ts_mov_b32 m0, %0" : "=&s"(keep) : "v"(voff), "s"(sbase), "s"(lds_dst) : "memory");
+}
 template <class Epi, class Sched, bool ALIGN_EPI = false, bool SP2 = false>
 __device__ __forceinline__ void gemm_phase(PG8_LAS unsigned char* lds, const Gemm g, const Sched& S, const Epi& E) {
     const int tid = tidx(), wid = __builtin_amdgcn_readfirstlane(tid >> 6), lane = tid & 63, wr = wid >> 2, wc = wid & 3, fr = lane & 15, fq = lane >> 4;
@@ -146,12 +150,13 @@
     const size_t kstepA = g.ablk ? (size_t)2048 : kstep;
     const size_t hstep = (size_t)HALF * g.ld * 2;
     const size_t tstep = 2 * hstep;
+    const unsigned ldsbase = (unsigned)(uintptr_t)lds;
     const unsigned ldsw = (unsigned)wid * 1024u;
     const int aoff = lds_byte(wr * 64 + fr, fq * 8), boff = lds_byte(wc * 32 + fr, fq * 8);
 #define PG8_SA(b, h) (((b) * 2 + (h)) * HTB)
 #define PG8_SB(b, h) ((4 + (b) * 2 + (h)) * HTB)
 #define PG8_STAGE(bufoff, gbase, voff) do { _Pragma("unroll") for (int _i = 0; _i < 2; ++_i) \
-        __builtin_amdgcn_global_load_lds((const unsigned*)((const char*)(gbase) + (voff)[_i]), (PG8_LAS unsigned*)(lds + (bufoff) + ldsw + _i * 8192), 16, 0, 0); } while (0)
+        glds_piece((const char*)(gbase), (voff)[_i], (unsigned)__builtin_amdgcn_readfirstlane((int)(ldsbase + (bufoff) + ldsw + _i * 8192))); } while (0)
 #define PG8_LDA(dst, b, h) do { _Pragma("unroll") for (int m = 0; m < 4; ++m) _Pragma("unroll") for (int k = 0; k < 2; ++k) dst[m][k] = *(const PG8_LAS bf16x8*)(lds + PG8_SA(b, h) + aoff + m * 2048 + k * 1024); } while (0)
 #define PG8_LDB(dst, b, h) do { _Pragma("unroll") for (int n = 0; n < 2; ++n) _Pragma("unroll") for (int k = 0; k < 2; ++k) dst[n][k] = *(const PG8_LAS bf16x8*)(lds + PG8_SB(b, h) + boff + n * 2048 + k * 1024); } while (0)
 #define PG8_MMA(ai, bj, At, Bt) do { __builtin_amdgcn_s_setprio(1); _Pragma("unroll") for (int k = 0; k < 2; ++k) _Pragma("unroll") for (int m = 0; m < 4; ++m) _Pragma("unroll") for (int n = 0; n < 2; ++n)   \
@@ -226,7 +231,8 @@
         }
         if constexpr (ALIGN_EPI) { if (wr == 0) PG8_BAR; }
         if constexpr (!Epi::AFTER_DRAIN) { const int t2_ = tidx(); const int fr_ = t2_ & 15, fq_ = (t2_ & 63) >> 4;
-                                           E(acc, cur, wr, wc, fr_, fq_); S.done(cur); }
+                                           E(acc, cur, wr, wc, fr_, fq_); S.done(cur);
+                                           if constexpr (Epi::DRAIN_AFTER) __builtin_amdgcn_s_waitcnt(0x0F70); else __builtin_amdgcn_s_waitcnt(0x0F78); }
         if (!has_next) break;
 #pragma unroll
         for (int a = 0; a < 2; ++a)
@@ -491,10 +497,23 @@
     v4u w; w.x = pg8::cvt_pk_bf16(a.x, a.y); w.y = pg8::cvt_pk_bf16(a.z, a.w); w.z = pg8::cvt_pk_bf16(b.x, b.y); w.w = pg8::cvt_pk_bf16(b.z, b.w); __builtin_nontemporal_store(w, (v4u*)dst);
 }
 __device__ __forceinline__ float sq4(const pg8::f32x4 v) { return (v.x * v.x + v.y * v.y) + (v.z * v.z + v.w * v.w); }
-struct EpiResidA {
-    static constexpr bool PERM = true, AFTER_DRAIN = false;
+template <bool F32IN> struct EpiResidA {
+    static constexpr bool PERM = true, AFTER_DRAIN = false; static constexpr bool DRAIN_AFTER = false;
     const float* hin_lat; const float* hin_ctx;
     const float* gm_in; float* hout; const float* gate; const float* gm; bf16_t* XN; float* RSSH;
+    __device__ __forceinline__ void row_out(const pg8::f32x4 (&acc)[2][2][4][2], const pg8::f32x4 (&b)[2][2], const pg8::f32x4 (&gg)[2][2], const pg8::f32x4 (&gmv)[2][2],
+                                            int ai, int m, int row, int cb, int pn, int wc, int fq) const {
+        float ss = 0.f;
+#pragma unroll
+        for (int bj = 0; bj < 2; ++bj) {
+            const pg8::f32x4 h0 = b[bj][0] + gg[bj][0] * acc[ai][bj][m][0], h1 = b[bj][1] + gg[bj][1] * acc[ai][bj][m][1];
+            ss += sq4(h0) + sq4(h1);
+            if (hout) { float* ho = hout + (size_t)row * 1024 + cb + bj * 128; *(pg8::f32x4*)ho = h0; *(pg8::f32x4*)(ho + 4) = h1; }
+            if (gm) st8(XN + (size_t)row * 1024 + cb + bj * 128, h0 * gmv[bj][0], h1 * gmv[bj][1]);
+        }
+        ss += shfl_xor_f(ss, 16); ss += shfl_xor_f(ss, 32);
+        if (fq == 0) RSSH[(size_t)row * 16 + pn * 4 + wc] = ss;
+    }
     __device__ __forceinline__ void operator()(const pg8::f32x4 (&acc)[2][2][4][2], const pg8::Unit& u, int wr, int wc, int fr, int fq) const {
         const int mr = modrow(u.pm * 256), cb = u.pn * 256 + wc * 32 + 8 * fq;
         pg8::f32x4 gg[2][2], gmv[2][2], rgi[2][2];
@@ -503,29 +522,39 @@
 #pragma unroll
             for (int n = 0; n < 2; ++n) { gg[bj][n] = *(const pg8::f32x4*)(gate + (size_t)mr * 6144 + cb + bj * 128 + n * 4);
                                           gmv[bj][n] = gm ? *(const pg8::f32x4*)(gm + (size_t)mr * 1024 + cb + bj * 128 + n * 4) : (pg8::f32x4){0.f, 0.f, 0.f, 0.f};
-                                          if (!hin_lat) { const pg8::f32x4 g_ = *(const pg8::f32x4*)(gm_in + (size_t)mr * 1024 + cb + bj * 128 + n * 4);
+                                          if constexpr (!F32IN) { const pg8::f32x4 g_ = *(const pg8::f32x4*)(gm_in + (size_t)mr * 1024 + cb + bj * 128 + n * 4);
                                                           rgi[bj][n] = (pg8::f32x4){1.0f / g_.x, 1.0f / g_.y, 1.0f / g_.z, 1.0f / g_.w}; } }
-#pragma unroll
-        for (int ai = 0; ai < 2; ++ai)
-#pragma unroll
-            for (int m = 0; m < 4; ++m) {
-                const int row = u.pm * 256 + ai * 128 + wr * 64 + m * 16 + fr;
-                float ss = 0.f;
-#pragma unroll
-                for (int bj = 0; bj < 2; ++bj) {
-                    pg8::f32x4 b0, b1;
-                    if (hin_lat) { const float* hi = (row < ML ? hin_lat + (size_t)row * 1024 : hin_ctx + (size_t)(row - ML) * 1024) + cb + bj * 128; b0 = *(const pg8::f32x4*)hi; b1 = *(const pg8::f32x4*)(hi + 4); }
-                    else { const v4u w = *(const v4u*)(XN + (size_t)row * 1024 + cb + bj * 128);
-                           b0 = (pg8::f32x4){__uint_as_float(w.x << 16), __uint_as_float(w.x & 0xffff0000u), __uint_as_float(w.y << 16), __uint_as_float(w.y & 0xffff0000u)} * rgi[bj][0];
-                           b1 = (pg8::f32x4){__uint_as_float(w.z << 16), __uint_as_float(w.z & 0xffff0000u), __uint_as_float(w.w << 16), __uint_as_float(w.w & 0xffff0000u)} * rgi[bj][1]; }
-                    const pg8::f32x4 h0 = b0 + gg[bj][0] * acc[ai][bj][m][0], h1 = b1 + gg[bj][1] * acc[ai][bj][m][1];
-                    ss += sq4(h0) + sq4(h1);
-                    if (hout) { float* ho = hout + (size_t)row * 1024 + cb + bj * 128; *(pg8::f32x4*)ho = h0; *(pg8::f32x4*)(ho + 4) = h1; }
-                    if (gm) st8(XN + (size_t)row * 1024 + cb + bj * 128, h0 * gmv[bj][0], h1 * gmv[bj][1]);
-                }
-                ss += shfl_xor_f(ss, 16); ss += shfl_xor_f(ss, 32);
-                if (fq == 0) RSSH[(size_t)row * 16 + u.pn * 4 + wc] = ss;
+        if constexpr (F32IN) {
+#pragma unroll
+            for (int g = 0; g < 4; ++g) {
+                pg8::f32x4 raw[2][2][2];
+#pragma unroll
+                for (int k = 0; k < 2; ++k) { const int ai = g >> 1, m = (g & 1) * 2 + k, row = u.pm * 256 + ai * 128 + wr * 64 + m * 16 + fr;
+                    const float* hi = (row < ML ? hin_lat + (size_t)row * 1024 : hin_ctx + (size_t)(row - ML) * 1024) + cb;
+#pragma unroll
+                    for (int bj = 0; bj < 2; ++bj) { raw[k][bj][0] = *(const pg8::f32x4*)(hi + bj * 128); raw[k][bj][1] = *(const pg8::f32x4*)(hi + bj * 128 + 4); } }
+#pragma unroll
+                for (int k = 0; k < 2; ++k) { const int ai = g >> 1, m = (g & 1) * 2 + k, row = u.pm * 256 + ai * 128 + wr * 64 + m * 16 + fr;
+                    row_out(acc, raw[k], gg, gmv, ai, m, row, cb, u.pn, wc, fq); }
             }
+        } else {
+#pragma unroll
+            for (int ai = 0; ai < 2; ++ai) {
+                v4u raw[4][2];
+#pragma unroll
+                for (int m = 0; m < 4; ++m) { const int row = u.pm * 256 + ai * 128 + wr * 64 + m * 16 + fr;
+#pragma unroll
+                    for (int bj = 0; bj < 2; ++bj) raw[m][bj] = *(const v4u*)(XN + (size_t)row * 1024 + cb + bj * 128); }
+#pragma unroll
+                for (int m = 0; m < 4; ++m) { const int row = u.pm * 256 + ai * 128 + wr * 64 + m * 16 + fr;
+                    pg8::f32x4 b[2][2];
+#pragma unroll
+                    for (int bj = 0; bj < 2; ++bj) { const v4u w = raw[m][bj];
+                        b[bj][0] = (pg8::f32x4){__uint_as_float(w.x << 16), __uint_as_float(w.x & 0xffff0000u), __uint_as_float(w.y << 16), __uint_as_float(w.y & 0xffff0000u)} * rgi[bj][0];
+                        b[bj][1] = (pg8::f32x4){__uint_as_float(w.z << 16), __uint_as_float(w.z & 0xffff0000u), __uint_as_float(w.w << 16), __uint_as_float(w.w & 0xffff0000u)} * rgi[bj][1]; }
+                    row_out(acc, b, gg, gmv, ai, m, row, cb, u.pn, wc, fq); }
+            }
+        }
     }
 };
 __device__ __forceinline__ float rstd16(const float* rssh, int row, int fq) {
@@ -534,8 +563,19 @@
     s += shfl_xor_f(s, 16); s += shfl_xor_f(s, 32);
     return 1.0f / sqrtf(s * (1.0f / 1024.0f) + EPS);
 }
+__device__ __forceinline__ void rstd16x8(float (&rr)[2][4], const float* rssh, int row0, int fq) {
+    pg8::f32x4 pa[2][4];
+#pragma unroll
+    for (int ai = 0; ai < 2; ++ai)
+#pragma unroll
+        for (int m = 0; m < 4; ++m) pa[ai][m] = *(const pg8::f32x4*)(rssh + (size_t)(row0 + ai * 128 + m * 16) * 16 + 4 * fq);
+#pragma unroll
+    for (int ai = 0; ai < 2; ++ai)
+#pragma unroll
+        for (int m = 0; m < 4; ++m) { float s = (pa[ai][m].x + pa[ai][m].y) + (pa[ai][m].z + pa[ai][m].w); s += shfl_xor_f(s, 16); s += shfl_xor_f(s, 32); rr[ai][m] = 1.0f / sqrtf(s * (1.0f / 1024.0f) + EPS); }
+}
 struct EpiMlp1 {
-    static constexpr bool PERM = true, AFTER_DRAIN = false;
+    static constexpr bool PERM = true, AFTER_DRAIN = false; static constexpr bool DRAIN_AFTER = false;
     bf16_t* O; const float* RSSH; const float* bias;
     __device__ __forceinline__ void operator()(const pg8::f32x4 (&acc)[2][2][4][2], const pg8::Unit& u, int wr, int wc, int fr, int fq) const {
         const int mr = modrow(u.pm * 256), cb = u.pn * 256 + wc * 32 + 8 * fq;
@@ -544,12 +584,14 @@
         for (int bj = 0; bj < 2; ++bj)
 #pragma unroll
             for (int n = 0; n < 2; ++n) bv[bj][n] = *(const pg8::f32x4*)(bias + (size_t)mr * 4096 + cb + bj * 128 + n * 4);
+        float rr[2][4];
+        rstd16x8(rr, RSSH, u.pm * 256 + wr * 64 + fr, fq);
 #pragma unroll
         for (int ai = 0; ai < 2; ++ai)
 #pragma unroll
             for (int m = 0; m < 4; ++m) {
                 const int row = u.pm * 256 + ai * 128 + wr * 64 + m * 16 + fr;
-                const float r = rstd16(RSSH, row, fq);
+                const float r = rr[ai][m];
 #pragma unroll
                 for (int bj = 0; bj < 2; ++bj) {
                     pg8::f32x4 v[2];
@@ -562,7 +604,7 @@
     }
 };
 struct EpiInproj {
-    static constexpr bool PERM = true, AFTER_DRAIN = false;
+    static constexpr bool PERM = true, AFTER_DRAIN = false; static constexpr bool DRAIN_AFTER = false;
     bf16_t *ZF, *QS, *KS, *VS, *CQ, *CKV, *KR; float *RSSQ, *RSSKV; const float *cosh, *sinh, *cosr, *sinr; const float* RSSH; const float* bias;
     __device__ __forceinline__ void operator()(const pg8::f32x4 (&acc_in)[2][2][4][2], const pg8::Unit& u, int wr, int wc, int fr, int fq) const {
         const int pn = u.pn, c8 = wc * 32 + 8 * fq;
@@ -570,7 +612,20 @@
 #pragma unroll
         for (int bj = 0; bj < 2; ++bj)
 #pragma unroll
-            for (int n = 0; n < 2; ++n) bv[bj][n] = RSSH ? *(const pg8::f32x4*)(bias + (size_t)modrow(u.pm * 256) * NIN_PAD + pn * 256 + c8 + bj * 128 + n * 4) : (pg8::f32x4){0.f, 0.f, 0.f, 0.f};
+            for (int n = 0; n < 2; ++n) bv[bj][n] = (RSSH && (pn != 6 || wc == 0)) ? *(const pg8::f32x4*)(bias + (size_t)modrow(u.pm * 256) * NIN_PAD + pn * 256 + c8 + bj * 128 + n * 4) : (pg8::f32x4){0.f, 0.f, 0.f, 0.f};
+        float rr[2][4];
+        if (RSSH && (pn != 6 || wc == 0)) rstd16x8(rr, RSSH, u.pm * 256 + wr * 64 + fr, fq);
+        const bool rot = (pn == 2 || pn == 3), rotk = (pn == 6 && wc == 0);
+        pg8::f32x4 tc[2][4], ts[2][4];
+        if (rot || rotk) {
+#pragma unroll
+            for (int ai = 0; ai < 2; ++ai)
+#pragma unroll
+                for (int m = 0; m < 4; ++m) { const int row = u.pm * 256 + ai * 128 + wr * 64 + m * 16 + fr, s = row & 4095;
+                    const float* pc = rot ? cosh + s * 32 + 16 * (wc & 1) + 4 * fq : cosr + s * 16 + 4 * fq; const float* ps = rot ? sinh + s * 32 + 16 * (wc & 1) + 4 * fq : sinr + s * 16 + 4 * fq;
+                    if (row < ML) { tc[ai][m] = *(const pg8::f32x4*)pc; ts[ai][m] = *(const pg8::f32x4*)ps; } else { tc[ai][m] = (pg8::f32x4){1.f, 1.f, 1.f, 1.f}; ts[ai][m] = (pg8::f32x4){0.f, 0.f, 0.f, 0.f}; } }
+        }
+        __builtin_amdgcn_s_waitcnt(0x0F70);
 #pragma unroll
         for (int ai = 0; ai < 2; ++ai)
 #pragma unroll
@@ -582,7 +637,7 @@
                 for (int bj = 0; bj < 2; ++bj)
 #pragma unroll
                     for (int n = 0; n < 2; ++n) a[bj][n] = acc_in[ai][bj][m][n];
-                if (RSSH) { const float r = rstd16(RSSH, row, fq);
+                if (RSSH) { const float r = rr[ai][m];
 #pragma unroll
                     for (int bj = 0; bj < 2; ++bj)
 #pragma unroll
@@ -596,7 +651,7 @@
                     for (int bj = 0; bj < 2; ++bj) {
                         const int H = (pn - 2) * 4 + bj * 2 + (wc >> 1);
                         pg8::f32x4 y1 = a[bj][0], y2 = a[bj][1];
-                        if (lat) { const pg8::f32x4 c4 = *(const pg8::f32x4*)(cosh + s * 32 + i0), s4 = *(const pg8::f32x4*)(sinh + s * 32 + i0);
+                        if (lat) { const pg8::f32x4 c4 = tc[ai][m], s4 = ts[ai][m];
                                    const pg8::f32x4 x1 = y1, x2 = y2; y1 = x1 * c4 - x2 * s4; y2 = x1 * s4 + x2 * c4; }
                         if (H < 6) { y1 = y1 * (0.125f * 1.4426950408889634f); y2 = y2 * (0.125f * 1.4426950408889634f);
                                      st8(QS + (size_t)row * 384 + H * 64 + 32 * e + 8 * fq, y1, y2); }
@@ -618,7 +673,7 @@
                     }
                 } else if (wc == 0) {
                     pg8::f32x4 y1 = a[0][0], y2 = a[0][1];
-                    if (lat) { const pg8::f32x4 c4 = *(const pg8::f32x4*)(cosr + s * 16 + 4 * fq), s4 = *(const pg8::f32x4*)(sinr + s * 16 + 4 * fq);
+                    if (lat) { const pg8::f32x4 c4 = tc[ai][m], s4 = ts[ai][m];
                                const pg8::f32x4 x1 = y1, x2 = y2; y1 = x1 * c4 - x2 * s4; y2 = x1 * s4 + x2 * c4; }
                     st8(KR + ((size_t)((row >> 6) * 4 + fq) * 64 + (row & 63)) * 8, y1, y2);
                 }
@@ -626,23 +681,33 @@
     }
 };
 struct EpiUpQ {
-    static constexpr bool PERM = true, AFTER_DRAIN = false;
+    static constexpr bool PERM = true, AFTER_DRAIN = false; static constexpr bool DRAIN_AFTER = false;
     bf16_t* QM; const float* RSSQ; const float *cosr, *sinr;
     __device__ __forceinline__ void operator()(const pg8::f32x4 (&acc)[2][2][4][2], const pg8::Unit& u, int wr, int wc, int fr, int fq) const {
+        v2u_f pq[2][4]; pg8::f32x4 tc[2][4], ts[2][4];
+        const bool anyrot = (u.pn * 8 + 4 + wc >= 12) || (u.pn * 8 + wc >= 12);
+#pragma unroll
+        for (int ai = 0; ai < 2; ++ai)
+#pragma unroll
+            for (int m = 0; m < 4; ++m) { const int row = u.pm * 256 + ai * 128 + wr * 64 + m * 16 + fr, s = row & 4095;
+                pq[ai][m] = *(const v2u_f*)(RSSQ + (size_t)row * 8 + 2 * fq);
+                if (anyrot && row < ML) { tc[ai][m] = *(const pg8::f32x4*)(cosr + s * 16 + 4 * fq); ts[ai][m] = *(const pg8::f32x4*)(sinr + s * 16 + 4 * fq); }
+                else { tc[ai][m] = (pg8::f32x4){1.f, 1.f, 1.f, 1.f}; ts[ai][m] = (pg8::f32x4){0.f, 0.f, 0.f, 0.f}; } }
+        __builtin_amdgcn_s_waitcnt(0x0F70);
 #pragma unroll
         for (int ai = 0; ai < 2; ++ai)
 #pragma unroll
             for (int m = 0; m < 4; ++m) {
                 const int row = u.pm * 256 + ai * 128 + wr * 64 + m * 16 + fr;
-                const bool lat = row < ML; const int s = row & 4095;
-                float r; { const v2u_f pa = *(const v2u_f*)(RSSQ + (size_t)row * 8 + 2 * fq); float s_ = pa.x + pa.y; s_ += shfl_xor_f(s_, 16); s_ += shfl_xor_f(s_, 32);
+                const bool lat = row < ML;
+                float r; { const v2u_f pa = pq[ai][m]; float s_ = pa.x + pa.y; s_ += shfl_xor_f(s_, 16); s_ += shfl_xor_f(s_, 32);
                            r = (0.10206207261596577f * 1.4426950408889634f) / sqrtf(s_ * (1.0f / 256.0f) + EPS); }
 #pragma unroll
                 for (int bj = 0; bj < 2; ++bj) {
                     const int grp = u.pn * 8 + bj * 4 + wc;
                     if (grp < 18) {
                         pg8::f32x4 y1 = acc[ai][bj][m][0] * r, y2 = acc[ai][bj][m][1] * r;
-                        if (grp >= 12 && lat) { const pg8::f32x4 c4 = *(const pg8::f32x4*)(cosr + s * 16 + 4 * fq), s4 = *(const pg8::f32x4*)(sinr + s * 16 + 4 * fq);
+                        if (grp >= 12 && lat) { const pg8::f32x4 c4 = tc[ai][m], s4 = ts[ai][m];
                                                 const pg8::f32x4 x1 = y1, x2 = y2; y1 = x1 * c4 - x2 * s4; y2 = x1 * s4 + x2 * c4; }
                         st8(QM + (size_t)row * QMW + grp * 32 + 8 * fq, y1, y2);
                     }
@@ -651,15 +716,21 @@
     }
 };
 struct EpiUpKV {
-    static constexpr bool PERM = true, AFTER_DRAIN = false;
+    static constexpr bool PERM = true, AFTER_DRAIN = false; static constexpr bool DRAIN_AFTER = false;
     bf16_t *KN, *VM; const float* RSSKV;
     __device__ __forceinline__ void operator()(const pg8::f32x4 (&acc)[2][2][4][2], const pg8::Unit& u, int wr, int wc, int fr, int fq) const {
+        float pk_[2][4];
+#pragma unroll
+        for (int ai = 0; ai < 2; ++ai)
+#pragma unroll
+            for (int m = 0; m < 4; ++m) pk_[ai][m] = RSSKV[(size_t)(u.pm * 256 + ai * 128 + wr * 64 + m * 16 + fr) * 4 + fq];
+        __builtin_amdgcn_s_waitcnt(0x0F70);
 #pragma unroll
         for (int ai = 0; ai < 2; ++ai)
 #pragma unroll
             for (int m = 0; m < 4; ++m) {
                 const int row = u.pm * 256 + ai * 128 + wr * 64 + m * 16 + fr;
-                float r; { float s_ = RSSKV[(size_t)row * 4 + fq]; s_ += shfl_xor_f(s_, 16); s_ += shfl_xor_f(s_, 32); r = 1.0f / sqrtf(s_ * (1.0f / 128.0f) + EPS); }
+                float r; { float s_ = pk_[ai][m]; s_ += shfl_xor_f(s_, 16); s_ += shfl_xor_f(s_, 32); r = 1.0f / sqrtf(s_ * (1.0f / 128.0f) + EPS); }
 #pragma unroll
                 for (int bj = 0; bj < 2; ++bj) {
                     const int cb = u.pn * 2 + bj, tile = row >> 6, rit = row & 63;
@@ -1144,7 +1215,7 @@
     for (int d0 = 0; d0 < NS; ++d0) qr[d0] = *reinterpret_cast<const bf16x8*>(Qw + d0 * 16);
   }
   float mhat = 0.f, l_reg = 0.f; f32x16 o[2]; o[0] = f32x16{}; o[1] = f32x16{}; f32x16 negm = f32x16{}; asm volatile("" : "+v"(negm));
-#define CMASK(P0, P1, t) do { if (MODE == 1 && !isctx && (t) >= 4) wmask(P0, P1, kstart + ((t) - 4) * 64, qpos, hi); } while (0)
+#define CMASK(P0, P1, t) do { if (MODE == 1 && !isctx && (t) >= 4) { const int d_ = kstart + ((t) - 4) * 64 - (q0 + wid * QBLK); if (d_ < -97 || d_ > 65) wmask(P0, P1, kstart + ((t) - 4) * 64, qpos, hi); } } while (0)
   bool resc = false;
 #define START(P0, P1) do { const float rm = rowmax(P0, P1); resc = false; \
     { const float dl = rm; mhat = fadd_s(mhat, dl); \
@@ -1330,7 +1401,7 @@
     __device__ __forceinline__ void done(const pg8::Unit&) const {}
 };
 struct EpiSlab {
-    static constexpr bool PERM = true, AFTER_DRAIN = false;
+    static constexpr bool PERM = true, AFTER_DRAIN = false; static constexpr bool DRAIN_AFTER = false;
     float* slab;
     __device__ __forceinline__ void operator()(const pg8::f32x4 (&acc)[2][2][4][2], const pg8::Unit& u, int wr, int wc, int fr, int fq) const {
         float* base = slab + (size_t)(u.ko >> 9) * MC * 1024 + u.pn * 256 + wc * 32 + 8 * fq;
@@ -1395,15 +1466,18 @@
                     EpiUpKV E{ws_kn(p), ws_vm(p), ws_rsskv(p)}; pg8::gemm_phase<EpiUpKV, pg8::StaticOrder, true, true>(lds, g, S, E); } break;
         case 107: fp_attn(p, l, !last, lds, bid, nb); break;
         case 103: { pg8::Gemm g{ws_mix(p), ws_wout_t(p, l), nrows, 1024, 1024, 1024, 0}; pg8::StaticOrder S; S.init(nrows, 1024, nb, bid);
-                    EpiResidA E{l == 0 ? p.x : nullptr, p.ctx, ws_gm(p, 1, 0), nullptr, ws_mod(p) + (size_t)(l * 9) * 6144 + 2048, ws_gm(p, l, 1), ws_xn(p), ws_rssh(p)};
-                    pg8::gemm_phase<EpiResidA, pg8::StaticOrder, true, true>(lds, g, S, E); } break;
+                    EpiResidA<false> E{nullptr, nullptr, ws_gm(p, 1, 0), nullptr, ws_mod(p) + (size_t)(l * 9) * 6144 + 2048, ws_gm(p, l, 1), ws_xn(p), ws_rssh(p)};
+                    pg8::gemm_phase<EpiResidA<false>, pg8::StaticOrder, true, true>(lds, g, S, E); } break;
+        case 119: { pg8::Gemm g{ws_mix(p), ws_wout_t(p, l), nrows, 1024, 1024, 1024, 0}; pg8::StaticOrder S; S.init(nrows, 1024, nb, bid);
+                    EpiResidA<true> E{p.x, p.ctx, ws_gm(p, 1, 0), nullptr, ws_mod(p) + (size_t)(l * 9) * 6144 + 2048, ws_gm(p, l, 1), ws_xn(p), ws_rssh(p)};
+                    pg8::gemm_phase<EpiResidA<true>, pg8::StaticOrder, true, true>(lds, g, S, E); } break;
         case 104: fp_xn(p, l, 1, nrows, bid, nb); break;
         case 105: { pg8::Gemm g{ws_xn(p), ws_w1_t(p, l), nrows, DFF, 1024, 1024, 0}; pg8::StaticOrder S; S.init(nrows, DFF, nb, bid);
                     EpiMlp1 E{ws_hid(p), ws_rssh(p), ws_bias2(p, l)}; pg8::gemm_phase<EpiMlp1, pg8::StaticOrder, true, true>(lds, g, S, E); } break;
         case 106: { const int mrows = ML;
                     pg8::Gemm g{ws_hid(p), ws_w2_t(p, l), mrows, 1024, DFF, DFF, 1}; pg8::StaticOrder S; S.init(mrows, 1024, nb, bid);
-                    EpiResidA E{nullptr, nullptr, ws_gm(p, l, 1), nullptr, ws_mod(p) + (size_t)(l * 9) * 6144 + 5120, last ? ws_gfin(p) : ws_gm(p, 1, 0), ws_xn(p), ws_rssh(p)};
-                    pg8::gemm_phase<EpiResidA, pg8::StaticOrder, true, true>(lds, g, S, E); } break;
+                    EpiResidA<false> E{nullptr, nullptr, ws_gm(p, l, 1), nullptr, ws_mod(p) + (size_t)(l * 9) * 6144 + 5120, last ? ws_gfin(p) : ws_gm(p, 1, 0), ws_xn(p), ws_rssh(p)};
+                    pg8::gemm_phase<EpiResidA<false>, pg8::StaticOrder, true, true>(lds, g, S, E); } break;
         case 117: { pg8::Gemm g{ws_hid(p), ws_w2_t(p, 0), MT, 1024, 512, DFF, 1}; CtxSplitOrder S{nb, bid};
                     EpiSlab E{(float*)(p.ws + O_MIX)}; pg8::gemm_phase<EpiSlab, CtxSplitOrder, true, true>(lds, g, S, E); } break;
         case 118: fp_ctx_finalize(p, bid, nb); break;
@@ -1438,16 +1512,16 @@
 }
 __device__ __forceinline__ void xcd_barrier_complete(unsigned* bar, unsigned x, unsigned& nloc, unsigned& nx) {
     const unsigned G = gridDim.x * gridDim.y * gridDim.z;
-    unsigned sum, cnt, mine, sp = 0u;
+    unsigned sum, cnt, mine, msk, sp = 0u;
     for (;;) {
-        sum = 0u; cnt = 0u; mine = 0u;
-#pragma unroll
-        for (unsigned j = 0; j < 16; ++j) { const unsigned c = xb_ld(&bar[XB_XCNT(j)]); sum += c; cnt += (c > 0u) ? 1u : 0u; mine = (j == x) ? c : mine; }
+        sum = 0u; cnt = 0u; mine = 0u; msk = 0u;
+#pragma unroll
+        for (unsigned j = 0; j < 16; ++j) { const unsigned c = xb_ld(&bar[XB_XCNT(j)]); sum += c; cnt += (c > 0u) ? 1u : 0u; msk |= (c > 0u) ? (1u << j) : 0u; mine = (j == x) ? c : mine; }
         if (sum == G) break;
         __builtin_amdgcn_s_sleep(1);
         if ((++sp & 255u) == 0u) { if (xb_ld(&bar[XB_TMO])) break; if (sp > XB_SPIN_CAP) { atomicAdd(&bar[XB_TMO], 1u); break; } }
     }
-    nloc = mine > 0u ? mine : 1u; nx = cnt > 0u ? cnt : 1u;
+    nloc = mine > 0u ? mine : 1u; nx = msk != 0u ? msk : (1u << x);
 }
 
 __device__ __forceinline__ void xcd_barrier(const XcdBarrier& b) {
@@ -1463,18 +1537,27 @@
         if (old + 1u == (gen + 1u) * nloc) {
             __builtin_amdgcn_fence(__ATOMIC_RELEASE, "agent");
             asm volatile("s_waitcnt vmcnt(0)" ::: "memory");
-            const unsigned og = xb_add(&bar[XB_TOP], 1u);
-            const unsigned tg = og / nx;
-            if (og + 1u == (tg + 1u) * nx) xb_add(&bar[XB_TOPGEN], 1u);
-            else XB_SPIN(xb_ld(&bar[XB_TOPGEN]) == tg, bar);
-            __builtin_amdgcn_fence(__ATOMIC_ACQUIRE, "agent");
-            xb_add(&bar[XB_XGEN(b.x)], 1u);
-            asm volatile("s_waitcnt vmcnt(0)" ::: "memory");
-        } else {
-            XB_SPIN(xb_ld(&bar[XB_XGEN(b.x)]) == gen, bar);
-            __builtin_amdgcn_fence(__ATOMIC_ACQUIRE, "agent");
-            asm volatile("s_waitcnt vmcnt(0)" ::: "memory");
+            (void)xb_add(&bar[XB_XGEN(b.x)], 1u);
         }
+        { unsigned sp_ = 0u;
+          for (;;) {
+              unsigned f[8], done = 0u;
+#pragma unroll
+              for (unsigned j = 0; j < 8; ++j) f[j] = xb_ld(&bar[XB_XGEN(j)]);
+#pragma unroll
+              for (unsigned j = 0; j < 8; ++j) done |= (f[j] > gen) ? (1u << j) : 0u;
+              if (nx >> 8) {
+#pragma unroll
+                  for (unsigned j = 8; j < 16; ++j) f[j - 8] = xb_ld(&bar[XB_XGEN(j)]);
+#pragma unroll
+                  for (unsigned j = 8; j < 16; ++j) done |= (f[j - 8] > gen) ? (1u << j) : 0u;
+              }
+              if ((done & nx) == nx) break;
+              __builtin_amdgcn_s_sleep(1);
+              if ((++sp_ & 255u) == 0u) { if (xb_ld(&bar[XB_TMO])) break; if (sp_ > XB_SPIN_CAP) { atomicAdd(&bar[XB_TMO], 1u); break; } }
+          } }
+        __builtin_amdgcn_fence(__ATOMIC_ACQUIRE, "agent");
+        asm volatile("s_waitcnt vmcnt(0)" ::: "memory");
     }
     __syncthreads();
 }
@@ -1488,6 +1571,7 @@
     asm volatile("" : "+s"(kp));
     XcdBarrier b; b.bar = (unsigned*)(kp->ws + O_CTL); b.x = xb_xcc_id(); b.st = (volatile LAS unsigned*)(lds + LDS_MISC_OFF) + 8;
     xcd_barrier(b);
+    __builtin_amdgcn_s_waitcnt(0);
 #endif
 }
 __global__ void __launch_bounds__(FAST_THREADS, 2) mega_kernel(P p) {
@@ -1509,7 +1593,8 @@
         PH(l, 102); GSYNC();
         PH(l, 108); PH(l, 109); PH(l, 110); if (l == 0) PH(l, 114); GSYNC();
         PH(l, 107); PH(l, 111); GSYNC();
-        PH(l, 103); GSYNC();
+        if (l == 0) PH(l, 119); else PH(l, 103);
+        GSYNC();
         PH(l, 105); GSYNC();
         PH(l, 106); if (l == 0) PH(l, 117); GSYNC();
         if (l == 0) { PH(l, 118); GSYNC(); }
@@ -1551,14 +1636,14 @@
     static int init = 0;
     if (!init) {
 #define SETA(PH) if (hipFuncSetAttribute((const void*)k_fast<PH>, hipFuncAttributeMaxDynamicSharedMemorySize, FAST_LDS) != hipSuccess) { fprintf(stderr, "hipFuncSetAttribute failed\n"); return; }
-        SETA(100) SETA(101) SETA(102) SETA(103) SETA(104) SETA(105) SETA(106) SETA(107) SETA(108) SETA(109) SETA(110) SETA(111) SETA(112) SETA(113) SETA(114) SETA(117) SETA(118)
+        SETA(100) SETA(101) SETA(102) SETA(103) SETA(104) SETA(105) SETA(106) SETA(107) SETA(108) SETA(109) SETA(110) SETA(111) SETA(112) SETA(113) SETA(114) SETA(117) SETA(118) SETA(119)
         init = 1; }
     const int GF = 256;
 #define FAST(l, ph) k_fast<ph><<<GF, FAST_THREADS, FAST_LDS, stream>>>(p, l)
     FAST(0, 100); FAST(0, 112);
     for (int l = 0; l < DEPTH; ++l) {
         if (l == 0) FAST(l, 101); FAST(l, 102); FAST(l, 108); FAST(l, 109); FAST(l, 110); if (l == 0) FAST(l, 114); FAST(l, 107); FAST(l, 111);
-        FAST(l, 103); FAST(l, 105); FAST(l, 106); if (l == 0) { FAST(l, 117); FAST(l, 118); }
+        if (l == 0) FAST(l, 119); else FAST(l, 103); FAST(l, 105); FAST(l, 106); if (l == 0) { FAST(l, 117); FAST(l, 118); }
     }
     FAST(0, 113);
 #endif
```

Result: faster. 2.402 ms (-3.2%).
